# Optimization experiments

Hardware: AMD Instinct MI355X
Metric: run time of the kernel (lower is better)

The kernel has to match this reference:

```python
"""Hybrid bidirectional encoder trunk: 2 layers with parallel head groups, then a final RMSNorm.

Input  x: (BATCH, SEQ, D_MODEL) float32.  Output: (BATCH, SEQ, D_MODEL).
Each layer: RMSNorm, then one combined input projection whose columns are split among three
head groups that all read the same normalised input:
  A) differential attention (4 heads, two softmax maps per head, learned lambda, shared T5 bias)
  B) bidirectional multi-scale retention in chunkwise-recurrent form (4 heads, forward and
     backward scans with separate learned decays, summed)
  C) multi-scale centred pooling mixer (4 channel groups, windows 2/4/8/16, cumulative-sum
     mean minus token, per-group linear map, per-channel scale).
Every group is multiplied by its own SiLU gate path, the three groups are concatenated and
mapped back by one output projection, then added to the residual stream.
"""
import math
import jax, jax.numpy as jnp
from jax import lax
import numpy as np

D_MODEL = 1024
BATCH = 16
SEQ = 2048
DEPTH = 2

D_BRANCH = 512
D_MIX = 3 * D_BRANCH
A_HEADS = 4
A_QK_DIM = 64
A_V_DIM = 2 * A_QK_DIM
A_QK_COLS = A_HEADS * 2 * A_QK_DIM
A_V_COLS = A_HEADS * A_V_DIM
B_HEADS = 4
B_QK_DIM = 64
B_V_DIM = 128
B_QK_COLS = B_HEADS * B_QK_DIM
B_V_COLS = B_HEADS * B_V_DIM
RET_CHUNK = 128
ROPE_BASE = 10000.0
C_GROUPS = 4
C_GROUP_DIM = D_BRANCH // C_GROUPS
POOL_WINDOWS = (2, 4, 8, 16)
NUM_BUCKETS = 32
MAX_DISTANCE = 128
Q_BLOCK = 128
EPS = 1e-6
COLUMN_SIZES = (A_QK_COLS, A_QK_COLS, A_V_COLS, D_BRANCH,
                B_QK_COLS, B_QK_COLS, B_V_COLS, D_BRANCH,
                D_BRANCH, D_BRANCH)
D_IN = 2 * A_QK_COLS + A_V_COLS + 2 * B_QK_COLS + B_V_COLS + 4 * D_BRANCH


def rmsnorm(x, w):
    xf = x.astype(jnp.float32)
    y = xf * lax.rsqrt(jnp.mean(xf * xf, axis=-1, keepdims=True) + EPS)
    return (y * w.astype(jnp.float32)).astype(x.dtype)


def t5_bucket(rel):
    half = NUM_BUCKETS // 2
    max_exact = half // 2
    ret = jnp.where(rel > 0, half, 0)
    n = jnp.abs(rel)
    nf = jnp.maximum(n, 1).astype(jnp.float32)
    large = max_exact + (jnp.log(nf / max_exact) / math.log(MAX_DISTANCE / max_exact)
                         * (half - max_exact)).astype(jnp.int32)
    large = jnp.minimum(large, half - 1)
    return ret + jnp.where(n < max_exact, n, large)


def diff_attention(q, k, v, rel_bias, lam, lam_init, subln_w):
    B_, S_ = q.shape[0], q.shape[1]
    nb = S_ // Q_BLOCK
    scale = A_QK_DIM ** -0.5
    k_pos = jnp.arange(S_, dtype=jnp.int32)
    qb = q.reshape(B_, nb, Q_BLOCK, A_HEADS, 2, A_QK_DIM).transpose(1, 0, 2, 3, 4, 5)
    bias_table = rel_bias.astype(jnp.float32)

    def block(args):
        q_blk, i = args
        q_pos = i * Q_BLOCK + jnp.arange(Q_BLOCK, dtype=jnp.int32)
        bias = bias_table[t5_bucket(k_pos[None, :] - q_pos[:, None])]
        bias = bias.transpose(2, 0, 1)[None, :, None]
        logits = jnp.einsum('bqhmd,bkhmd->bhmqk', q_blk, k).astype(jnp.float32) * scale + bias
        p = jax.nn.softmax(logits, axis=-1)
        attn = p[:, :, 0] - lam * p[:, :, 1]
        return jnp.einsum('bhqk,bkhd->bqhd', attn.astype(v.dtype), v)

    o = lax.map(block, (qb, jnp.arange(nb, dtype=jnp.int32)))
    o = o.transpose(1, 0, 2, 3, 4).reshape(B_, S_, A_HEADS, A_V_DIM)
    o = rmsnorm(o, subln_w) * (1.0 - lam_init)
    return o.reshape(B_, S_, A_V_COLS)


def rotary(t):
    S_, d = t.shape[1], t.shape[-1]
    half = d // 2
    theta = 1.0 / (ROPE_BASE ** jnp.linspace(0.0, 1.0, half, dtype=jnp.float32))
    ang = jnp.arange(S_, dtype=jnp.float32)[:, None] * theta[None, :]
    cos = jnp.cos(ang)[None, :, None, :]
    sin = jnp.sin(ang)[None, :, None, :]
    t1, t2 = t[..., :half], t[..., half:]
    return jnp.concatenate([t1 * cos - t2 * sin, t1 * sin + t2 * cos], axis=-1)


def retention_dir(q, k, v, log_gamma, strict):
    B_, H, S_, dk = q.shape
    dv = v.shape[-1]
    C = RET_CHUNK
    nc = S_ // C
    idx = jnp.arange(C, dtype=jnp.float32)
    diff = idx[:, None] - idx[None, :]
    mask = (diff > 0) if strict else (diff >= 0)
    decay_intra = jnp.where(mask[None], jnp.exp(log_gamma[:, None, None] * jnp.maximum(diff, 0.0)[None]), 0.0)
    q_dec = jnp.exp(log_gamma[:, None] * (idx + 1.0)[None])[:, :, None]
    k_dec = jnp.exp(log_gamma[:, None] * (C - 1.0 - idx)[None])[:, :, None]
    chunk_dec = jnp.exp(log_gamma * C)[:, None, None]
    qc = q.reshape(B_, H, nc, C, dk).transpose(2, 0, 1, 3, 4)
    kc = k.reshape(B_, H, nc, C, dk).transpose(2, 0, 1, 3, 4)
    vc = v.reshape(B_, H, nc, C, dv).transpose(2, 0, 1, 3, 4)

    def step(R, inp):
        qi, ki, vi = inp
        inner = jnp.einsum('bhnd,bhmd->bhnm', qi, ki) * decay_intra
        out = (jnp.einsum('bhnm,bhmv->bhnv', inner, vi)
               + jnp.einsum('bhnd,bhdv->bhnv', qi * q_dec, R))
        R = R * chunk_dec + jnp.einsum('bhmd,bhmv->bhdv', ki * k_dec, vi)
        return R, out

    R0 = jnp.zeros((B_, H, dk, dv), jnp.float32)
    _, o = lax.scan(step, R0, (qc, kc, vc))
    return o.transpose(1, 2, 0, 3, 4).reshape(B_, H, S_, dv)


def retention(q, k, v, decay_logit):
    B_, S_ = q.shape[0], q.shape[1]
    qf = rotary(q.astype(jnp.float32))
    kf = rotary(k.astype(jnp.float32)) * (B_QK_DIM ** -0.5)
    qf = qf.transpose(0, 2, 1, 3)
    kf = kf.transpose(0, 2, 1, 3)
    vf = v.astype(jnp.float32).transpose(0, 2, 1, 3)
    log_gamma = jax.nn.log_sigmoid(decay_logit.astype(jnp.float32))
    fwd = retention_dir(qf, kf, vf, log_gamma[0], False)
    bwd = retention_dir(jnp.flip(qf, 2), jnp.flip(kf, 2), jnp.flip(vf, 2), log_gamma[1], True)
    o = fwd + jnp.flip(bwd, 2)
    o = o * lax.rsqrt(jnp.mean(o * o, axis=-1, keepdims=True) + EPS)
    return o.transpose(0, 2, 1, 3).reshape(B_, S_, B_V_COLS).astype(v.dtype)


def multiscale_pool(u, pool_w, pool_scale):
    B_, S_ = u.shape[0], u.shape[1]
    uf = u.astype(jnp.float32)
    cs = jnp.concatenate([jnp.zeros_like(uf[:, :1]), jnp.cumsum(uf, axis=1)], axis=1)
    pos = jnp.arange(S_, dtype=jnp.int32)
    outs = []
    for g, w in enumerate(POOL_WINDOWS):
        lo_c, hi_c = g * C_GROUP_DIM, (g + 1) * C_GROUP_DIM
        lo = jnp.clip(pos - w // 2, 0, S_)
        hi = jnp.clip(pos + (w - w // 2), 0, S_)
        window_sum = cs[:, hi, lo_c:hi_c] - cs[:, lo, lo_c:hi_c]
        count = (hi - lo).astype(jnp.float32)[None, :, None]
        outs.append(window_sum / count - uf[:, :, lo_c:hi_c])
    pooled = jnp.stack(outs, axis=2)
    y = jnp.einsum('bsgc,gcd->bsgd', pooled, pool_w.astype(jnp.float32)).reshape(B_, S_, D_BRANCH)
    return (y * pool_scale.astype(jnp.float32)).astype(u.dtype)


def hybrid_layer(x, layer_idx, norm_w, w_in, diff_lambda, diff_subln_w, ret_decay_logit,
                 pool_w, pool_scale, w_out, rel_bias):
    B_, S_ = x.shape[0], x.shape[1]
    h = rmsnorm(x, norm_w)
    proj = jnp.einsum('bsd,de->bse', h, w_in)
    splits = [int(s) for s in np.cumsum(COLUMN_SIZES)[:-1]]
    aq, ak, av, ag, bq, bk, bv, bg, cu, cg = jnp.split(proj, splits, axis=-1)

    lam_init = 0.8 - 0.6 * math.exp(-0.3 * layer_idx)
    lf = diff_lambda.astype(jnp.float32)
    lam = jnp.exp(jnp.sum(lf[0] * lf[1])) - jnp.exp(jnp.sum(lf[2] * lf[3])) + lam_init
    o_a = diff_attention(aq.reshape(B_, S_, A_HEADS, 2, A_QK_DIM),
                         ak.reshape(B_, S_, A_HEADS, 2, A_QK_DIM),
                         av.reshape(B_, S_, A_HEADS, A_V_DIM),
                         rel_bias, lam, lam_init, diff_subln_w)
    o_a = o_a * jax.nn.silu(ag)

    o_b = retention(bq.reshape(B_, S_, B_HEADS, B_QK_DIM),
                    bk.reshape(B_, S_, B_HEADS, B_QK_DIM),
                    bv.reshape(B_, S_, B_HEADS, B_V_DIM),
                    ret_decay_logit)
    o_b = o_b * jax.nn.silu(bg)

    o_c = multiscale_pool(cu, pool_w, pool_scale) * jax.nn.silu(cg)

    mixed = jnp.concatenate([o_a, o_b, o_c], axis=-1)
    return x + jnp.einsum('bse,ed->bsd', mixed, w_out)


def setup_inputs(seed: int = 0) -> dict:
    key = jax.random.key(seed)
    ks = jax.random.split(key, 11)
    x = jax.random.normal(ks[0], (BATCH, SEQ, D_MODEL), jnp.float32)
    norm_w = 1.0 + 0.05 * jax.random.normal(ks[1], (DEPTH, D_MODEL), jnp.float32)
    w_in = jax.random.normal(ks[2], (DEPTH, D_MODEL, D_IN), jnp.float32) * D_MODEL ** -0.5
    diff_lambda = 0.1 * jax.random.normal(ks[3], (DEPTH, 4, A_QK_DIM), jnp.float32)
    diff_subln_w = 1.0 + 0.05 * jax.random.normal(ks[4], (DEPTH, A_V_DIM), jnp.float32)
    e = jnp.stack([5.0 + jnp.arange(B_HEADS, dtype=jnp.float32),
                   5.5 + jnp.arange(B_HEADS, dtype=jnp.float32)])
    ret_decay_logit = (jnp.log(jnp.power(2.0, e) - 1.0)[None]
                       + 0.05 * jax.random.normal(ks[5], (DEPTH, 2, B_HEADS), jnp.float32))
    pool_w = jax.random.normal(ks[6], (DEPTH, C_GROUPS, C_GROUP_DIM, C_GROUP_DIM), jnp.float32) * C_GROUP_DIM ** -0.5
    pool_scale = 0.5 + 0.1 * jax.random.normal(ks[7], (DEPTH, D_BRANCH), jnp.float32)
    w_out = jax.random.normal(ks[8], (DEPTH, D_MIX, D_MODEL), jnp.float32) * D_MIX ** -0.5
    rel_bias = 0.1 * jax.random.normal(ks[9], (NUM_BUCKETS, A_HEADS), jnp.float32)
    final_norm_w = 1.0 + 0.05 * jax.random.normal(ks[10], (D_MODEL,), jnp.float32)
    return {'x': x, 'norm_w': norm_w, 'w_in': w_in, 'diff_lambda': diff_lambda,
            'diff_subln_w': diff_subln_w, 'ret_decay_logit': ret_decay_logit,
            'pool_w': pool_w, 'pool_scale': pool_scale, 'w_out': w_out,
            'rel_bias': rel_bias, 'final_norm_w': final_norm_w}


def reference(x, norm_w, w_in, diff_lambda, diff_subln_w, ret_decay_logit,
              pool_w, pool_scale, w_out, rel_bias, final_norm_w):
    h = x
    for l in range(DEPTH):
        h = hybrid_layer(h, l, norm_w[l], w_in[l], diff_lambda[l], diff_subln_w[l],
                         ret_decay_logit[l], pool_w[l], pool_scale[l], w_out[l], rel_bias)
    return rmsnorm(h, final_norm_w)
```

## Files before the change

### kernel.hip

```cpp
#include <hip/hip_runtime.h>
#include <hip/hip_cooperative_groups.h>
#include <cstdint>
#include <cstdio>
namespace cg = cooperative_groups;

constexpr int BATCH = 16, SEQ = 2048, DM = 1024, T = BATCH * SEQ;
constexpr int DIN = 4608, DMIX = 1536;
constexpr int C_AQ = 0, C_AK = 512, C_AV = 1024, C_AG = 1536, C_BQ = 2048, C_BK = 2304, C_BV = 2560, C_BG = 3072, C_CU = 3584, C_CG = 4096;
constexpr float EPS = 1e-6f;
constexpr int WGM_P1 = 4;
constexpr int NT = 512;
constexpr int LDS_BYTES = 163840;

typedef unsigned short bf16_t;
__device__ __forceinline__ bf16_t f2bf(float f) { unsigned u = __float_as_uint(f); u += 0x7fffu + ((u >> 16) & 1u); return (bf16_t)(u >> 16); }
__device__ __forceinline__ float bf2f(bf16_t b) { return __uint_as_float(((unsigned)b) << 16); }
__device__ __forceinline__ float bfr(float f) { return bf2f(f2bf(f)); }
__device__ __forceinline__ float silu(float v) { return v * __builtin_amdgcn_rcpf(1.f + __builtin_amdgcn_exp2f(v * -1.4426950408889634f)); }
__device__ __forceinline__ unsigned pk2(float lo, float hi) { return (unsigned)f2bf(lo) | ((unsigned)f2bf(hi) << 16); }

constexpr size_t MiB = 1u << 20;
constexpr size_t WS_CONST = 768 * 1024;
constexpr size_t WS_CNT = 49152;
constexpr size_t WS_PCNT = 16384;
constexpr size_t WS_SLOT = 1 * MiB + 131072;
constexpr size_t WS_BIAS = 1 * MiB;
constexpr size_t WS_RSS0 = 2 * MiB;
constexpr size_t WS_RSS1 = 2 * MiB + 512 * 1024;
constexpr size_t WS_ROT = 3 * MiB;
constexpr size_t WS_WIN = 4 * MiB;
constexpr size_t WS_WOUT = 22 * MiB;
constexpr size_t WS_XB = 32 * MiB;
constexpr size_t WS_PROJ = 96 * MiB;
constexpr size_t WS_MIX = 384 * MiB;

struct Params {
    const float *x, *norm_w, *w_in, *diff_lambda, *subln, *decay, *pool_w, *pool_scale, *w_out, *rel_bias, *fnw;
    float* out; unsigned char* ws; int use_cg_sync; int pad_;
};
__device__ __forceinline__ void dma16(const void* base, unsigned voff, unsigned ldsaddr) {
    asm volatile("s_mov_b32 m0, %2\n\ts_nop 0\n\tglobal_load_lds_dwordx4 %0, %1" :: "v"(voff), "s"(base), "s"(ldsaddr) : "memory", "m0");
}

#define LAS __attribute__((address_space(3)))
#define XB_TMO      128
#define XB_XCNT(j)  (256  + 64 * (j))
#define XB_XSUB(j)  (1280 + 64 * (j))
#define XB_XGEN(j)  (2304 + 64 * (j))
#define XB_TOP      3328
#define XB_TOPGEN   3392
#define XCD_BAR_WORDS 3456
#define XB_SPIN_CAP (1u << 18)

__device__ __forceinline__ unsigned xb_ld(unsigned* p)              { return __hip_atomic_load(p, __ATOMIC_RELAXED, __HIP_MEMORY_SCOPE_AGENT); }
__device__ __forceinline__ unsigned xb_add(unsigned* p, unsigned v) { return __hip_atomic_fetch_add(p, v, __ATOMIC_RELAXED, __HIP_MEMORY_SCOPE_AGENT); }
__device__ __forceinline__ unsigned xb_xcc_id() { return (unsigned)__builtin_amdgcn_s_getreg((3 << 11) | 20) & 0xFu; }
#define XB_SPIN(cond, bar) do { unsigned _sp = 0; while (cond) { __builtin_amdgcn_s_sleep(1); \
    if ((++_sp & 255u) == 0u) { if (xb_ld(&(bar)[XB_TMO])) break; if (_sp > XB_SPIN_CAP) { atomicAdd(&(bar)[XB_TMO], 1u); break; } } } } while (0)

struct XcdBarrier {
    unsigned* bar; unsigned x;
    volatile LAS unsigned* st;
};

__device__ __forceinline__ XcdBarrier xcd_barrier_post(unsigned* bar, volatile LAS unsigned* st) {
    XcdBarrier b; b.bar = bar; b.x = xb_xcc_id(); b.st = st;
    if (threadIdx.x == 0) (void)xb_add(&bar[XB_XCNT(b.x)], 1u);
    return b;
}
__device__ __forceinline__ void xcd_barrier_complete(unsigned* bar, unsigned x, unsigned& nloc, unsigned& nx) {
    const unsigned G = gridDim.x * gridDim.y * gridDim.z;
    unsigned sum, cnt, mine, sp = 0u;
    for (;;) {
        sum = 0u; cnt = 0u; mine = 0u;
#pragma unroll
        for (unsigned j = 0; j < 16; ++j) { const unsigned c = xb_ld(&bar[XB_XCNT(j)]); sum += c; cnt += (c > 0u) ? 1u : 0u; mine = (j == x) ? c : mine; }
        if (sum == G) break;
        __builtin_amdgcn_s_sleep(1);
        if ((++sp & 255u) == 0u) { if (xb_ld(&bar[XB_TMO])) break; if (sp > XB_SPIN_CAP) { atomicAdd(&bar[XB_TMO], 1u); break; } }
    }
    nloc = mine > 0u ? mine : 1u; nx = cnt > 0u ? cnt : 1u;
}

__device__ __forceinline__ void xcd_barrier(const XcdBarrier& b) {
    asm volatile("s_waitcnt vmcnt(0)" ::: "memory");
    __syncthreads();
    if (threadIdx.x == 0) {
        unsigned* bar = b.bar;
        unsigned bx_ = b.x; asm volatile("" : "+s"(bx_));
        __builtin_amdgcn_s_waitcnt(0);
        unsigned nloc = b.st[0], nx = b.st[1];
        if (nloc == 0u) { xcd_barrier_complete(bar, bx_, nloc, nx); b.st[0] = nloc; b.st[1] = nx; }
        const unsigned old = xb_add(&bar[XB_XSUB(bx_)], 1u);
        const unsigned gen = old / nloc;
        if (old + 1u == (gen + 1u) * nloc) {
            __builtin_amdgcn_fence(__ATOMIC_RELEASE, "agent");
            asm volatile("s_waitcnt vmcnt(0)" ::: "memory");
            const unsigned og = xb_add(&bar[XB_TOP], 1u);
            const unsigned tg = og / nx;
            if (og + 1u == (tg + 1u) * nx) xb_add(&bar[XB_TOPGEN], 1u);
            else XB_SPIN(xb_ld(&bar[XB_TOPGEN]) == tg, bar);
            __builtin_amdgcn_fence(__ATOMIC_ACQUIRE, "agent");
            xb_add(&bar[XB_XGEN(bx_)], 1u);
            asm volatile("s_waitcnt vmcnt(0)" ::: "memory");
        } else {
            XB_SPIN(xb_ld(&bar[XB_XGEN(bx_)]) == gen, bar);
            __builtin_amdgcn_fence(__ATOMIC_ACQUIRE, "agent");
            asm volatile("s_waitcnt vmcnt(0)" ::: "memory");
        }
    }
    __syncthreads();
}

namespace pg8 {
#define PG8_LAS __attribute__((address_space(3)))
typedef unsigned short bf16_t;
typedef short bf16x8 __attribute__((ext_vector_type(8)));
typedef float f32x4 __attribute__((ext_vector_type(4)));
typedef unsigned u32x4 __attribute__((ext_vector_type(4)));
constexpr int BM = 256, BK = 64, HALF = 128, HTB = HALF * BK * 2  , STAGE_BYTES = 8 * HTB, NXCD = 8, WGM = 8;

__host__ __device__ __forceinline__ int lds_byte(int r, int c) { const int st = (r >> 4) * 2 + (c >> 5), rr = r & 15, cc = c & 31, ob = rr * 64 + cc * 2; return st * 1024 + (ob ^ (((ob >> 9) & 1) << 5)); }
__host__ __device__ __forceinline__ void stage_rc(int b, int& R, int& C) { const int st = b / 1024, sb = b % 1024, swz = sb ^ (((sb >> 9) & 1) << 5); R = (st >> 1) * 16 + swz / 64; C = (st & 1) * 32 + (swz % 64) / 2; }
__host__ __device__ __forceinline__ int perm32(int rho) { const int n = rho >> 4, i = rho & 15; return 8 * (i >> 2) + 4 * n + (i & 3); }

struct Unit { int pm, pn; };
struct Gemm { const bf16_t* A; const bf16_t* Bt; int M, N, K; };

struct StaticOrder {
    int nM, nN, nwg, G, c, wgm;
    __host__ __device__ void init(int M, int N, int G_, int c_, int wgm_ = WGM) { nM = M / BM; nN = N / BM; nwg = nM * nN; G = G_; c = c_; wgm = wgm_; }
    __host__ __device__ bool next(int i, Unit& u) const {
        const long L = (long)i * G + c; if (L >= nwg) return false;
        int wgid = (int)L; { const int q = nwg / NXCD, r = nwg % NXCD, xcd = wgid % NXCD, off = wgid / NXCD; wgid = (xcd < r ? xcd * (q + 1) : r * (q + 1) + (xcd - r) * q) + off; }
        const int nig = wgm * nN, gid = wgid / nig, fm = gid * wgm, gsz = (nM - fm) < wgm ? (nM - fm) : wgm;
        u.pm = fm + ((wgid % nig) % gsz); u.pn = (wgid % nig) / gsz; return true;
    }
    __device__ __forceinline__ void a_ready(const Unit&) const {}
    __device__ __forceinline__ void done(const Unit&) const {}
};


__device__ __forceinline__ unsigned cvt_pk_bf16(float lo, float hi) { unsigned r; asm volatile("v_cvt_pk_bf16_f32 %0, %1, %2" : "=v"(r) : "v"(lo), "v"(hi)); return r; }
typedef float f32x2 __attribute__((ext_vector_type(2)));

template <class Epi, class Sched, bool ALIGN_EPI = false, bool SP2 = false>
__device__ __forceinline__ void gemm_phase(PG8_LAS unsigned char* lds, const Gemm g, const Sched& S, const Epi& E) {
    int tid_ = threadIdx.x; asm volatile("" : "+v"(tid_)); const int tid = tid_, wid = __builtin_amdgcn_readfirstlane(tid >> 6), lane = tid & 63, wr = wid >> 2, wc = wid & 3, fr = lane & 15, fq = lane >> 4;
    const int K = g.K, nt = K / BK;
    unsigned voffA[2], voffB[2];
#pragma unroll
    for (int i = 0; i < 2; ++i) { int R, C; stage_rc(tid * 16 + i * 8192, R, C); const int Rb = Epi::PERM ? ((R & ~31) + perm32(R & 31)) : R;
        voffA[i] = (unsigned)(R * K + C) * 2u; voffB[i] = (unsigned)(Rb * K + C) * 2u; }
    const size_t kstep = (size_t)(BK * 2);
    const size_t hstep = (size_t)HALF * K * 2;
    const size_t tstep = 2 * hstep;
    const unsigned ldsw = (unsigned)wid * 1024u;
    const int aoff = lds_byte(wr * 64 + fr, fq * 8), boff = lds_byte(wc * 32 + fr, fq * 8);
#define PG8_SA(b, h) (((b) * 2 + (h)) * HTB)
#define PG8_SB(b, h) ((4 + (b) * 2 + (h)) * HTB)
#define PG8_STAGE(bufoff, gbase, voff) do { _Pragma("unroll") for (int _i = 0; _i < 2; ++_i) \
        dma16((gbase), (voff)[_i], (unsigned)(size_t)(lds + (bufoff) + ldsw + _i * 8192)); } while (0)
#define PG8_LDA(dst, b, h) do { _Pragma("unroll") for (int m = 0; m < 4; ++m) _Pragma("unroll") for (int k = 0; k < 2; ++k) dst[m][k] = *(const PG8_LAS bf16x8*)(lds + PG8_SA(b, h) + aoff + m * 2048 + k * 1024); } while (0)
#define PG8_LDB(dst, b, h) do { _Pragma("unroll") for (int n = 0; n < 2; ++n) _Pragma("unroll") for (int k = 0; k < 2; ++k) dst[n][k] = *(const PG8_LAS bf16x8*)(lds + PG8_SB(b, h) + boff + n * 2048 + k * 1024); } while (0)
#define PG8_MMA(ai, bj, At, Bt) do { __builtin_amdgcn_s_setprio(1); _Pragma("unroll") for (int m = 0; m < 4; ++m) _Pragma("unroll") for (int n = 0; n < 2; ++n) _Pragma("unroll") for (int k = 0; k < 2; ++k) \
        acc[ai][bj][m][n] = __builtin_amdgcn_mfma_f32_16x16x32_bf16(Bt[n][k], At[m][k], acc[ai][bj][m][n], 0, 0, 0); __builtin_amdgcn_s_setprio(0); } while (0)
#define PG8_WAIT_V(n) asm volatile("s_waitcnt vmcnt(" #n ")" ::: "memory")
#define PG8_WAIT_L(n) asm volatile("s_waitcnt lgkmcnt(" #n ")" ::: "memory")
#define PG8_BAR __builtin_amdgcn_s_barrier()
#define PG8_SCHED __builtin_amdgcn_sched_barrier(0)
    Unit cur, nxt; int ui = 0;
    if (!S.next(0, cur)) return;
    f32x4 acc[2][2][4][2];
#pragma unroll
    for (int a = 0; a < 2; ++a)
#pragma unroll
        for (int b = 0; b < 2; ++b)
#pragma unroll
            for (int m = 0; m < 4; ++m)
#pragma unroll
                for (int n = 0; n < 2; ++n) acc[a][b][m][n] = (f32x4){0.f, 0.f, 0.f, 0.f};
    bf16x8 At[4][2], B0[2][2], B1[2][2];
    const char* cA = (const char*)g.A + (size_t)cur.pm * tstep; const char* cB = (const char*)g.Bt + (size_t)cur.pn * tstep;
    S.a_ready(cur);
    if constexpr (SP2) {
        PG8_STAGE(PG8_SB(0, 0), cB, voffB); PG8_STAGE(PG8_SB(0, 1), cB + hstep, voffB); PG8_STAGE(PG8_SA(0, 0), cA, voffA); PG8_STAGE(PG8_SA(0, 1), cA + hstep, voffA);
        if (wr == 1) PG8_BAR;
        PG8_WAIT_V(2); PG8_BAR;
        PG8_STAGE(PG8_SB(1, 0), cB + kstep, voffB); PG8_STAGE(PG8_SA(1, 0), cA + kstep, voffA); PG8_STAGE(PG8_SB(1, 1), cB + hstep + kstep, voffB);
        PG8_WAIT_V(6); PG8_BAR;
    } else {
        PG8_STAGE(PG8_SB(0, 0), cB, voffB); PG8_STAGE(PG8_SA(0, 0), cA, voffA); PG8_STAGE(PG8_SB(0, 1), cB + hstep, voffB); PG8_STAGE(PG8_SA(0, 1), cA + hstep, voffA);
        if (wr == 1) PG8_BAR;
        PG8_WAIT_V(4); PG8_BAR;
        PG8_STAGE(PG8_SB(1, 0), cB + kstep, voffB); PG8_STAGE(PG8_SA(1, 0), cA + kstep, voffA); PG8_STAGE(PG8_SB(1, 1), cB + hstep + kstep, voffB);
        PG8_WAIT_V(6); PG8_BAR;
    }
    for (;;) {
        const bool has_next = S.next(ui + 1, nxt);
        const char* nA = has_next ? (const char*)g.A + (size_t)nxt.pm * tstep : cA; const char* nB = has_next ? (const char*)g.Bt + (size_t)nxt.pn * tstep : cB;
        for (int t = 0; t < nt; t += 2) {
            const bool last = (t == nt - 2);
            const char* a1 = cA + (size_t)(t + 1) * kstep;
            const char* a2 = last ? nA : cA + (size_t)(t + 2) * kstep; const char* b2 = last ? nB : cB + (size_t)(t + 2) * kstep;
            const char* a3 = a2 + kstep; const char* b3 = b2 + kstep;
            if (last && has_next) S.a_ready(nxt);
            if constexpr (SP2) {
            PG8_LDB(B0, 0, 0); PG8_LDB(B1, 0, 1); PG8_SCHED; PG8_LDA(At, 0, 0); PG8_STAGE(PG8_SA(1, 1), a1 + hstep, voffA);
            PG8_WAIT_V(8); PG8_WAIT_L(0); PG8_BAR; PG8_MMA(0, 0, At, B0); PG8_MMA(0, 1, At, B1); PG8_BAR; PG8_SCHED;
            PG8_LDA(At, 0, 1); PG8_STAGE(PG8_SB(0, 0), b2, voffB); PG8_STAGE(PG8_SB(0, 1), b2 + hstep, voffB); PG8_STAGE(PG8_SA(0, 0), a2, voffA);
            PG8_WAIT_V(8); PG8_WAIT_L(0); PG8_BAR; PG8_MMA(1, 0, At, B0); PG8_MMA(1, 1, At, B1); PG8_BAR; PG8_SCHED;
            PG8_LDB(B0, 1, 0); PG8_LDB(B1, 1, 1); PG8_SCHED; PG8_LDA(At, 1, 0); PG8_STAGE(PG8_SA(0, 1), a2 + hstep, voffA);
            PG8_WAIT_V(8); PG8_WAIT_L(0); PG8_BAR; PG8_MMA(0, 0, At, B0); PG8_MMA(0, 1, At, B1); PG8_BAR; PG8_SCHED;
            PG8_LDA(At, 1, 1); PG8_STAGE(PG8_SB(1, 0), b3, voffB); PG8_STAGE(PG8_SB(1, 1), b3 + hstep, voffB); PG8_STAGE(PG8_SA(1, 0), a3, voffA);
            PG8_WAIT_V(8); PG8_WAIT_L(0); PG8_BAR; PG8_MMA(1, 0, At, B0); PG8_MMA(1, 1, At, B1); PG8_BAR; PG8_SCHED;
            } else {
            PG8_LDB(B0, 0, 0); PG8_SCHED; PG8_LDA(At, 0, 0); PG8_STAGE(PG8_SA(1, 1), a1 + hstep, voffA);
            PG8_WAIT_L(8); PG8_BAR; PG8_WAIT_L(0); PG8_MMA(0, 0, At, B0); PG8_BAR; PG8_SCHED;
            PG8_LDB(B1, 0, 1); PG8_STAGE(PG8_SB(0, 0), b2, voffB);
            PG8_BAR; PG8_WAIT_L(0); PG8_MMA(0, 1, At, B1); PG8_BAR;
            PG8_LDA(At, 0, 1); PG8_STAGE(PG8_SA(0, 0), a2, voffA);
            PG8_BAR; PG8_WAIT_L(0); PG8_MMA(1, 0, At, B0); PG8_BAR; PG8_SCHED;
            PG8_STAGE(PG8_SB(0, 1), b2 + hstep, voffB);
            PG8_WAIT_V(6); PG8_BAR; PG8_MMA(1, 1, At, B1); PG8_BAR;
            PG8_LDB(B0, 1, 0); PG8_SCHED; PG8_LDA(At, 1, 0); PG8_STAGE(PG8_SA(0, 1), a2 + hstep, voffA);
            PG8_WAIT_L(8); PG8_BAR; PG8_WAIT_L(0); PG8_MMA(0, 0, At, B0); PG8_BAR; PG8_SCHED;
            PG8_LDB(B1, 1, 1); PG8_STAGE(PG8_SB(1, 0), b3, voffB);
            PG8_BAR; PG8_WAIT_L(0); PG8_MMA(0, 1, At, B1); PG8_BAR;
            PG8_LDA(At, 1, 1); PG8_STAGE(PG8_SA(1, 0), a3, voffA);
            PG8_BAR; PG8_WAIT_L(0); PG8_MMA(1, 0, At, B0); PG8_BAR; PG8_SCHED;
            PG8_STAGE(PG8_SB(1, 1), b3 + hstep, voffB);
            PG8_WAIT_V(6); PG8_BAR; PG8_MMA(1, 1, At, B1); PG8_BAR;
            }
        }
        if constexpr (ALIGN_EPI) { if (wr == 0) PG8_BAR; }
        if constexpr (!Epi::AFTER_DRAIN) { E(acc, cur, wr, wc, fr, fq); S.done(cur); }
        if (!has_next) break;
#pragma unroll
        for (int a = 0; a < 2; ++a)
#pragma unroll
            for (int b = 0; b < 2; ++b)
#pragma unroll
                for (int m = 0; m < 4; ++m)
#pragma unroll
                    for (int n = 0; n < 2; ++n) acc[a][b][m][n] = (f32x4){0.f, 0.f, 0.f, 0.f};
        cur = nxt; cA = nA; cB = nB; ++ui;
        if constexpr (ALIGN_EPI) { if (wr == 1) PG8_BAR; }
    }
    PG8_WAIT_V(0);
    if constexpr (!ALIGN_EPI) { if (wr == 0) PG8_BAR; }
    PG8_BAR;
    if constexpr (Epi::AFTER_DRAIN) { E.fused(acc, cur, wr, wc, fr, fq, lds, wid, lane); S.done(cur); }
#undef PG8_SA
#undef PG8_SB
#undef PG8_STAGE
#undef PG8_LDA
#undef PG8_LDB
#undef PG8_MMA
#undef PG8_WAIT_V
#undef PG8_WAIT_L
#undef PG8_BAR
#undef PG8_SCHED
}
}

template <int LD> __device__ __forceinline__ void epi_put16(const pg8::u32x4& wa, const pg8::u32x4& wb, bf16_t* gbase, PG8_LAS unsigned char* sc, int fr, int fq, int lane) {
    *(PG8_LAS pg8::u32x4*)(sc + fr * 128 + ((fq ^ (fr & 7)) * 16)) = wa;
    *(PG8_LAS pg8::u32x4*)(sc + fr * 128 + (((4 + fq) ^ (fr & 7)) * 16)) = wb;
    asm volatile("s_waitcnt lgkmcnt(0)" ::: "memory");
    const int rr = lane >> 3, c = lane & 7;
    const pg8::u32x4 x0 = *(const PG8_LAS pg8::u32x4*)(sc + rr * 128 + ((c ^ (rr & 7)) * 16)), x1 = *(const PG8_LAS pg8::u32x4*)(sc + (rr + 8) * 128 + ((c ^ (rr & 7)) * 16));
    asm volatile("s_waitcnt lgkmcnt(0)" ::: "memory");
    *(pg8::u32x4*)(gbase + (size_t)rr * LD + c * 8) = x0; *(pg8::u32x4*)(gbase + (size_t)(rr + 8) * LD + c * 8) = x1;
}
__device__ __forceinline__ void epi_put32(const pg8::f32x4& va, const pg8::f32x4& vb, float* gbase, PG8_LAS unsigned char* sc, int fr, int fq, int lane) {
    *(PG8_LAS pg8::f32x4*)(sc + fr * 128 + (((2 * fq) ^ (fr & 7)) * 16)) = va;
    *(PG8_LAS pg8::f32x4*)(sc + fr * 128 + (((2 * fq + 1) ^ (fr & 7)) * 16)) = vb;
    asm volatile("s_waitcnt lgkmcnt(0)" ::: "memory");
    const int rr = lane >> 3, c = lane & 7;
    const pg8::f32x4 x0 = *(const PG8_LAS pg8::f32x4*)(sc + rr * 128 + ((c ^ (rr & 7)) * 16)), x1 = *(const PG8_LAS pg8::f32x4*)(sc + (rr + 8) * 128 + ((c ^ (rr & 7)) * 16));
    asm volatile("s_waitcnt lgkmcnt(0)" ::: "memory");
    *(pg8::f32x4*)(gbase + (size_t)rr * DM + c * 4) = x0; *(pg8::f32x4*)(gbase + (size_t)(rr + 8) * DM + c * 4) = x1;
}
struct EpiProj {
    static constexpr bool PERM = true, AFTER_DRAIN = false;
    bf16_t* O; const float* rowss; const float2* rot; PG8_LAS unsigned char* xs;
    __device__ __forceinline__ void operator()(const pg8::f32x4 (&acc)[2][2][4][2], const pg8::Unit& u, int wr, int wc, int fr, int fq) const {
        const int lane = fq * 16 + fr;
        PG8_LAS unsigned char* sc = xs + (wr * 4 + wc) * 2048;
        const int rowb = u.pm * 256 + wr * 64, colb = u.pn * 256 + wc * 64;
        const bool rotary = (u.pn == 8 || u.pn == 9);
        const bool gatep = (u.pn == 6 || u.pn == 7 || u.pn == 12 || u.pn == 13 || u.pn == 16 || u.pn == 17);
        float rsv[8];
#pragma unroll
        for (int i = 0; i < 8; ++i) rsv[i] = rowss[rowb + (i >> 2) * 128 + (i & 3) * 16 + fr];
#pragma unroll
        for (int ai = 0; ai < 2; ++ai)
#pragma unroll
            for (int m = 0; m < 4; ++m) {
                const int row = rowb + ai * 128 + m * 16 + fr;
                const float rs = rsqrtf(rsv[ai * 4 + m] * (1.f / DM) + EPS);
                pg8::f32x4 a0 = acc[ai][0][m][0] * rs, a1 = acc[ai][0][m][1] * rs, b0 = acc[ai][1][m][0] * rs, b1 = acc[ai][1][m][1] * rs;
                if (gatep) {
#pragma unroll
                    for (int j = 0; j < 4; ++j) { a0[j] = silu(a0[j]); a1[j] = silu(a1[j]); b0[j] = silu(b0[j]); b1[j] = silu(b1[j]); }
                }
                pg8::u32x4 w1, w2;
                if (rotary) {
                    const pg8::f32x4* cs = (const pg8::f32x4*)(rot + (size_t)(row & (SEQ - 1)) * 32 + 8 * fq);
                    const pg8::f32x4 c01 = cs[0], c23 = cs[1], c45 = cs[2], c67 = cs[3];
                    w1.x = pg8::cvt_pk_bf16(a0[0] * c01[0] - b0[0] * c01[1], a0[1] * c01[2] - b0[1] * c01[3]); w2.x = pg8::cvt_pk_bf16(a0[0] * c01[1] + b0[0] * c01[0], a0[1] * c01[3] + b0[1] * c01[2]);
                    w1.y = pg8::cvt_pk_bf16(a0[2] * c23[0] - b0[2] * c23[1], a0[3] * c23[2] - b0[3] * c23[3]); w2.y = pg8::cvt_pk_bf16(a0[2] * c23[1] + b0[2] * c23[0], a0[3] * c23[3] + b0[3] * c23[2]);
                    w1.z = pg8::cvt_pk_bf16(a1[0] * c45[0] - b1[0] * c45[1], a1[1] * c45[2] - b1[1] * c45[3]); w2.z = pg8::cvt_pk_bf16(a1[0] * c45[1] + b1[0] * c45[0], a1[1] * c45[3] + b1[1] * c45[2]);
                    w1.w = pg8::cvt_pk_bf16(a1[2] * c67[0] - b1[2] * c67[1], a1[3] * c67[2] - b1[3] * c67[3]); w2.w = pg8::cvt_pk_bf16(a1[2] * c67[1] + b1[2] * c67[0], a1[3] * c67[3] + b1[3] * c67[2]);
                } else {
                    w1.x = pg8::cvt_pk_bf16(a0[0], a0[1]); w1.y = pg8::cvt_pk_bf16(a0[2], a0[3]); w1.z = pg8::cvt_pk_bf16(a1[0], a1[1]); w1.w = pg8::cvt_pk_bf16(a1[2], a1[3]);
                    w2.x = pg8::cvt_pk_bf16(b0[0], b0[1]); w2.y = pg8::cvt_pk_bf16(b0[2], b0[3]); w2.z = pg8::cvt_pk_bf16(b1[0], b1[1]); w2.w = pg8::cvt_pk_bf16(b1[2], b1[3]);
                }
                epi_put16<DIN>(w1, w2, O + (size_t)(rowb + ai * 128 + m * 16) * DIN + colb, sc, fr, fq, lane);
            }
    }
};
template <int MODE> struct EpiOut {
    static constexpr bool PERM = true, AFTER_DRAIN = false;
    float* out; bf16_t* xb; float* rss; PG8_LAS unsigned char* xs;
    __device__ __forceinline__ void operator()(const pg8::f32x4 (&acc)[2][2][4][2], const pg8::Unit& u, int wr, int wc, int fr, int fq) const {
        const int lane = fq * 16 + fr;
        PG8_LAS unsigned char* sc = xs + (wr * 4 + wc) * 2048;
        const int rowb = u.pm * 256 + wr * 64, colb = u.pn * 256 + wc * 64;
        pg8::u32x4 xrv[8][2];
#pragma unroll
        for (int i = 0; i < 8; ++i)
#pragma unroll
            for (int bj = 0; bj < 2; ++bj) xrv[i][bj] = *(const pg8::u32x4*)(xb + (size_t)(rowb + (i >> 2) * 128 + (i & 3) * 16 + fr) * DM + colb + 8 * fq + bj * 32);
#pragma unroll
        for (int ai = 0; ai < 2; ++ai)
#pragma unroll
            for (int m = 0; m < 4; ++m) {
                const int row = rowb + ai * 128 + m * 16 + fr;
                float ss = 0.f; pg8::u32x4 w[2]; pg8::f32x4 v[2][2];
#pragma unroll
                for (int bj = 0; bj < 2; ++bj) {
                    const pg8::u32x4 xr = xrv[ai * 4 + m][bj];
                    pg8::f32x4 v0 = acc[ai][bj][m][0], v1 = acc[ai][bj][m][1];
                    v0[0] += __uint_as_float(xr.x << 16); v0[1] += __uint_as_float(xr.x & 0xffff0000u); v0[2] += __uint_as_float(xr.y << 16); v0[3] += __uint_as_float(xr.y & 0xffff0000u);
                    v1[0] += __uint_as_float(xr.z << 16); v1[1] += __uint_as_float(xr.z & 0xffff0000u); v1[2] += __uint_as_float(xr.w << 16); v1[3] += __uint_as_float(xr.w & 0xffff0000u);
                    v[bj][0] = v0; v[bj][1] = v1;
                    if (MODE == 0) {
                        w[bj].x = pg8::cvt_pk_bf16(v0[0], v0[1]); w[bj].y = pg8::cvt_pk_bf16(v0[2], v0[3]); w[bj].z = pg8::cvt_pk_bf16(v1[0], v1[1]); w[bj].w = pg8::cvt_pk_bf16(v1[2], v1[3]);
                        const float r0 = __uint_as_float(w[bj].x << 16), r1 = __uint_as_float(w[bj].x & 0xffff0000u), r2 = __uint_as_float(w[bj].y << 16), r3 = __uint_as_float(w[bj].y & 0xffff0000u);
                        const float r4 = __uint_as_float(w[bj].z << 16), r5 = __uint_as_float(w[bj].z & 0xffff0000u), r6 = __uint_as_float(w[bj].w << 16), r7 = __uint_as_float(w[bj].w & 0xffff0000u);
                        ss += (r0 * r0 + r1 * r1) + (r2 * r2 + r3 * r3) + (r4 * r4 + r5 * r5) + (r6 * r6 + r7 * r7);
                    }
                }
                if (MODE == 0) {
                    epi_put16<DM>(w[0], w[1], xb + (size_t)(rowb + ai * 128 + m * 16) * DM + colb, sc, fr, fq, lane);
                    ss += __shfl_xor(ss, 16); ss += __shfl_xor(ss, 32); if (fq == 0) atomicAdd(rss + row, ss);
                } else {
#pragma unroll
                    for (int bj = 0; bj < 2; ++bj) epi_put32(v[bj][0], v[bj][1], out + (size_t)(rowb + ai * 128 + m * 16) * DM + colb + bj * 32, sc, fr, fq, lane);
                }
            }
    }
};
struct EpiOutFinal {
    static constexpr bool PERM = true, AFTER_DRAIN = false;
    float* out; const bf16_t* xb; const float* fnw; float* slots; unsigned* cnt; PG8_LAS unsigned char* xl; PG8_LAS unsigned char* xs;
    __device__ __forceinline__ void operator()(const pg8::f32x4 (&acc_)[2][2][4][2], const pg8::Unit& u, int wr, int wc, int fr, int fq) const {
        pg8::f32x4 (&acc)[2][2][4][2] = const_cast<pg8::f32x4 (&)[2][2][4][2]>(acc_);
        int tid_ = threadIdx.x; asm volatile("" : "+v"(tid_));
        const int tid = tid_, lane = tid & 63, wid = __builtin_amdgcn_readfirstlane(tid >> 6);
        PG8_LAS float* Pl = (PG8_LAS float*)xl; PG8_LAS float* Sl = (PG8_LAS float*)(xl + 4096); PG8_LAS unsigned* flag = (PG8_LAS unsigned*)(xl + 5120);
        const int row0 = u.pm * 256 + wr * 64 + fr, col0 = u.pn * 256 + wc * 64 + 8 * fq;
        PG8_LAS unsigned char* sc = xs + (wr * 4 + wc) * 2048;
#pragma unroll
        for (int ai = 0; ai < 2; ++ai)
#pragma unroll
            for (int m = 0; m < 4; ++m) {
                const size_t off = (size_t)(row0 + ai * 128 + m * 16) * DM + col0;
                float ss = 0.f;
#pragma unroll
                for (int bj = 0; bj < 2; ++bj) {
                    const pg8::u32x4 xr = *(const pg8::u32x4*)(xb + off + bj * 32);
                    pg8::f32x4& v0 = acc[ai][bj][m][0]; pg8::f32x4& v1 = acc[ai][bj][m][1];
                    v0[0] += __uint_as_float(xr.x << 16); v0[1] += __uint_as_float(xr.x & 0xffff0000u); v0[2] += __uint_as_float(xr.y << 16); v0[3] += __uint_as_float(xr.y & 0xffff0000u);
                    v1[0] += __uint_as_float(xr.z << 16); v1[1] += __uint_as_float(xr.z & 0xffff0000u); v1[2] += __uint_as_float(xr.w << 16); v1[3] += __uint_as_float(xr.w & 0xffff0000u);
                    ss += (v0[0] * v0[0] + v0[1] * v0[1]) + (v0[2] * v0[2] + v0[3] * v0[3]) + (v1[0] * v1[0] + v1[1] * v1[1]) + (v1[2] * v1[2] + v1[3] * v1[3]);
                }
                ss += __shfl_xor(ss, 16); ss += __shfl_xor(ss, 32);
                if (fq == 0) Pl[(ai * 128 + wr * 64 + m * 16 + fr) * 4 + wc] = ss;
            }
        asm volatile("s_waitcnt lgkmcnt(0)\n\ts_barrier" ::: "memory");
        if (tid < 256) {
            const float s = (Pl[tid * 4] + Pl[tid * 4 + 1]) + (Pl[tid * 4 + 2] + Pl[tid * 4 + 3]);
            __hip_atomic_store(slots + ((size_t)(u.pm * 256 + tid) * 4 + u.pn), s, __ATOMIC_RELAXED, __HIP_MEMORY_SCOPE_AGENT);
        }
        asm volatile("s_waitcnt vmcnt(0)" ::: "memory");
        if (lane == 0) __hip_atomic_fetch_add(cnt + 64 * u.pm, 1u, __ATOMIC_RELAXED, __HIP_MEMORY_SCOPE_AGENT);
        if (wid == 0) {
            unsigned sp = 0;
            while ((unsigned)__builtin_amdgcn_readfirstlane(__hip_atomic_load(cnt + 64 * u.pm, __ATOMIC_RELAXED, __HIP_MEMORY_SCOPE_AGENT)) < 32u && ++sp < (1u << 22)) __builtin_amdgcn_s_sleep(1);
            __builtin_amdgcn_fence(__ATOMIC_ACQUIRE, "agent");
            if (lane == 0) flag[0] = sp;
        }
        asm volatile("s_waitcnt vmcnt(0) lgkmcnt(0)\n\ts_barrier" ::: "memory");
        if (tid < 256) {
            const float* sl = slots + (size_t)(u.pm * 256 + tid) * 4; float t = 0.f;
#pragma unroll
            for (int k = 0; k < 4; ++k) t += __hip_atomic_load(sl + k, __ATOMIC_RELAXED, __HIP_MEMORY_SCOPE_AGENT);
            Sl[tid] = rsqrtf(t * (1.f / DM) + EPS);
        }
        asm volatile("s_waitcnt vmcnt(0) lgkmcnt(0)\n\ts_barrier" ::: "memory");
        pg8::f32x4 w0[2], w1[2];
#pragma unroll
        for (int bj = 0; bj < 2; ++bj) { w0[bj] = *(const pg8::f32x4*)(fnw + col0 + bj * 32); w1[bj] = *(const pg8::f32x4*)(fnw + col0 + bj * 32 + 4); }
        const int lane_ = fq * 16 + fr;
#pragma unroll
        for (int ai = 0; ai < 2; ++ai)
#pragma unroll
            for (int m = 0; m < 4; ++m) {
                const int rl = ai * 128 + wr * 64 + m * 16 + fr; const float rs = Sl[rl];
#pragma unroll
                for (int bj = 0; bj < 2; ++bj)
                    epi_put32(acc[ai][bj][m][0] * rs * w0[bj], acc[ai][bj][m][1] * rs * w1[bj], out + (size_t)(u.pm * 256 + ai * 128 + wr * 64 + m * 16) * DM + u.pn * 256 + wc * 64 + bj * 32, sc, fr, fq, lane_);
            }
    }
};

__device__ __forceinline__ void ph_bias_table(const float* rel_bias, float* tbl, int gtid, int gsize) {
    for (int i = gtid; i < 4096; i += gsize) {
        int rel = i - 2048;
        int ret = rel > 0 ? 16 : 0;
        int n = rel < 0 ? -rel : rel;
        float nf = (float)(n > 1 ? n : 1);
        float lg = logf(nf / 8.0f) / 2.7725887298583984f * 8.0f;
        int large = 8 + (int)lg;
        if (large > 15) large = 15;
        int b = ret + (n < 8 ? n : large);
        for (int h = 0; h < 4; ++h) tbl[h * 4096 + i] = rel_bias[b * 4 + h] * 1.4426950408889634f;
    }
}
__device__ __forceinline__ void p0_transpose_item(const float* W, const float* sc, int K, int N, bf16_t* WT, LAS float* scr, int item, int lane, int nlim, float nscale, bool perm) {
    const int nblk = N / 32, kb = item / nblk, nb = item % nblk, k0 = 64 * kb, n0 = 32 * nb; const float ns = n0 < nlim ? nscale : 1.f;
    int n0o = n0; if (perm) { const int tb = n0 & ~255, rel = n0 & 255; n0o = tb + ((rel >> 5) & 1) * 128 + (rel >> 6) * 32; }
    float v[32];
#pragma unroll
    for (int i = 0; i < 32; ++i) v[i] = W[(size_t)(k0 + 2 * i + (lane >> 5)) * N + n0 + (lane & 31)];
    if (sc) {
#pragma unroll
        for (int i = 0; i < 32; ++i) v[i] *= sc[k0 + 2 * i + (lane >> 5)] * ns;
    }
#pragma unroll
    for (int i = 0; i < 32; ++i) scr[(2 * i + (lane >> 5)) * 33 + (lane & 31)] = v[i];
    asm volatile("s_waitcnt lgkmcnt(0)" ::: "memory");
    const int c = lane & 7;
#pragma unroll
    for (int j = 0; j < 4; ++j) { const int n = (lane >> 3) + 8 * j; const LAS float* s = scr + (8 * c) * 33 + n;
        uint4 o; o.x = pk2(s[0 * 33], s[1 * 33]); o.y = pk2(s[2 * 33], s[3 * 33]); o.z = pk2(s[4 * 33], s[5 * 33]); o.w = pk2(s[6 * 33], s[7 * 33]);
        *(uint4*)(WT + (size_t)(n0o + n) * K + k0 + 8 * c) = o; }
    asm volatile("s_waitcnt lgkmcnt(0)" ::: "memory");
}
__device__ __forceinline__ void ph_prologue(const Params& P, float* lds) {
    unsigned char* ws = P.ws;
    int tid_ = threadIdx.x; asm volatile("" : "+v"(tid_));
    const int lane = tid_ & 63, wave = tid_ >> 6;
    const int gw = blockIdx.x * (NT / 64) + wave, ngw = gridDim.x * (NT / 64);
    if (blockIdx.x == 0 && tid_ < 18) {
        float* ct = (float*)(ws + WS_CONST);
        if (tid_ < 16) ct[tid_] = -log1pf(expf(-P.decay[tid_])) * 1.4426950408889634f;
        else { const int l = tid_ - 16; const float* dl = P.diff_lambda + l * 256; float s01 = 0.f, s23 = 0.f;
            for (int d = 0; d < 64; ++d) { s01 += dl[d] * dl[64 + d]; s23 += dl[128 + d] * dl[192 + d]; }
            ct[16 + l] = expf(s01) - expf(s23) + (l == 0 ? 0.2f : 0.35550907f); }
    }
    ph_bias_table(P.rel_bias, (float*)(ws + WS_BIAS), blockIdx.x * NT + tid_, gridDim.x * NT);
    {
        float2* rot = (float2*)(ws + WS_ROT);
        for (int i = blockIdx.x * NT + tid_; i < SEQ * 32; i += gridDim.x * NT) {
            const int pr = i & 31, pos = i >> 5;
            const float theta = 1.0f / powf(10000.0f, (float)pr / 31.0f);
            const float ang = (float)pos * theta;
            rot[i] = make_float2(cosf(ang), sinf(ang));
        }
    }
    LAS float* scr = (LAS float*)lds + wave * (64 * 33);
    constexpr int I_IN = (DM / 64) * (DIN / 32), I_OUT = (DMIX / 64) * (DM / 32);
    constexpr int I_PW = (128 / 64) * (128 / 32);
    for (int it = gw; it < 8 * I_PW; it += ngw) { const int mtx = it / I_PW; p0_transpose_item(P.pool_w + (size_t)mtx * 128 * 128, nullptr, 128, 128, (bf16_t*)(ws + (28u << 20)) + (size_t)mtx * 128 * 128, scr, it % I_PW, lane, 0, 1.f, false); }
    for (int it = gw; it < 2 * (I_IN + I_OUT); it += ngw) {
        int r = it;
        if (r < 2 * I_IN) { const int l = r / I_IN; r -= l * I_IN; p0_transpose_item(P.w_in + (size_t)l * DM * DIN, P.norm_w + l * DM, DM, DIN, (bf16_t*)(ws + WS_WIN) + (size_t)l * DIN * DM, scr, r, lane, 512, 0.125f * 1.4426950408889634f, true); }
        else { r -= 2 * I_IN; const int l = r / I_OUT; r -= l * I_OUT; p0_transpose_item(P.w_out + (size_t)l * DMIX * DM, nullptr, DMIX, DM, (bf16_t*)(ws + WS_WOUT) + (size_t)l * DM * DMIX, scr, r, lane, 0, 1.f, true); }
    }
    float* rss0 = (float*)(ws + WS_RSS0); float* rss1 = (float*)(ws + WS_RSS1); bf16_t* xb = (bf16_t*)(ws + WS_XB);
    for (int row0 = gw * 4; row0 < T; row0 += ngw * 4) {
        float4 v[4][4];
#pragma unroll
        for (int q = 0; q < 4; ++q) { const float4* p = (const float4*)(P.x + (size_t)(row0 + q) * DM);
#pragma unroll
            for (int j = 0; j < 4; ++j) v[q][j] = p[lane + 64 * j]; }
#pragma unroll
        for (int q = 0; q < 4; ++q) {
            uint2* o = (uint2*)(xb + (size_t)(row0 + q) * DM);
            float s = 0.f;
#pragma unroll
            for (int j = 0; j < 4; ++j) { const float4 t = v[q][j]; s += t.x * t.x + t.y * t.y + t.z * t.z + t.w * t.w; uint2 w; w.x = pk2(t.x, t.y); w.y = pk2(t.z, t.w); o[lane + 64 * j] = w; }
#pragma unroll
            for (int of = 32; of > 0; of >>= 1) s += __shfl_xor(s, of);
            if (lane == 0) { rss0[row0 + q] = s; rss1[row0 + q] = 0.f; }
        }
    }
}

__device__ __forceinline__ void ph_final_norm(float* x, const float* w) {
    int tid_ = threadIdx.x; asm volatile("" : "+v"(tid_));
    const int lane = tid_ & 63, gw = blockIdx.x * (NT / 64) + (tid_ >> 6), ngw = gridDim.x * (NT / 64);
    for (int row = gw; row < T; row += ngw) {
        float4* p = (float4*)(x + (size_t)row * DM);
        float4 v[4]; float s = 0.f;
        for (int j = 0; j < 4; ++j) { v[j] = p[lane + 64 * j]; s += v[j].x * v[j].x + v[j].y * v[j].y + v[j].z * v[j].z + v[j].w * v[j].w; }
        for (int o = 32; o > 0; o >>= 1) s += __shfl_xor(s, o);
        const float r = rsqrtf(s * (1.f / DM) + EPS);
        for (int j = 0; j < 4; ++j) { float4 ww = ((const float4*)w)[lane + 64 * j]; float4 o4; o4.x = v[j].x * r * ww.x; o4.y = v[j].y * r * ww.y; o4.z = v[j].z * r * ww.z; o4.w = v[j].w * r * ww.w; p[lane + 64 * j] = o4; }
    }
}


namespace att {
#define ATT_LAS __attribute__((address_space(3)))
typedef short bf16x8 __attribute__((ext_vector_type(8)));
typedef short s16x4 __attribute__((ext_vector_type(4)));
typedef float f32x16 __attribute__((ext_vector_type(16)));
typedef ATT_LAS unsigned char* ldsp;
typedef unsigned u32x4 __attribute__((ext_vector_type(4)));
__device__ __forceinline__ int crow(int reg, int hh) { return (reg & 3) + 8 * (reg >> 2) + 4 * hh; }
__device__ __forceinline__ s16x4 vtr(ldsp p) { return __builtin_bit_cast(s16x4, __builtin_amdgcn_ds_read_tr16_b64_v4i16((ATT_LAS s16x4*)p)); }
typedef float f32x2_t __attribute__((ext_vector_type(2))); typedef __bf16 bf16x2_t __attribute__((ext_vector_type(2)));
__device__ __forceinline__ unsigned cvtpk(float lo, float hi) { f32x2_t v = {lo, hi}; bf16x2_t b = __builtin_convertvector(v, bf16x2_t); return __builtin_bit_cast(unsigned, b); }
#define ATT_MFMA(a, b, c) __builtin_amdgcn_mfma_f32_32x32x16_bf16((a), (b), (c), 0, 0, 0)

constexpr float ATT_THR = 6.0f;
__device__ __forceinline__ float max3f(float a, float b, float c) { float r; asm("v_max3_f32 %0, %1, %2, %3" : "=v"(r) : "v"(a), "v"(b), "v"(c)); return r; }
__device__ __forceinline__ float rowmax32(const f32x16& p0, const f32x16& p1) {
    float a = max3f(p0[0], p0[1], p1[0]), b = max3f(p0[2], p0[3], p1[1]); a = max3f(a, p1[2], p1[3]);
#pragma unroll
    for (int i = 4; i < 16; i += 4) { a = max3f(a, p0[i], p0[i + 1]); b = max3f(b, p0[i + 2], p0[i + 3]); a = max3f(a, p1[i], p1[i + 1]); b = max3f(b, p1[i + 2], p1[i + 3]); }
    float m = max3f(a, b, b);
    auto rr = __builtin_amdgcn_permlane32_swap(__float_as_uint(m), __float_as_uint(m), false, false);
    return max3f(__uint_as_float(rr[0]), __uint_as_float(rr[1]), m);
}

#define ATT_WAIT_BAR(N) asm volatile("s_waitcnt vmcnt(" #N ") lgkmcnt(0)\n\ts_barrier" ::: "memory")
#define ATT_ISSUE_K(pb, t) do { _Pragma("unroll") for (int i_ = 0; i_ < 2; ++i_) dma16((pb), ksrc[i_] + (unsigned)(t) * (128u * DIN), (unsigned)(size_t)(lds + KR + ((t) & 3) * 16384 + wid * 2048 + i_ * 1024)); } while (0)
#define ATT_ISSUE_V(pb, t) do { _Pragma("unroll") for (int i_ = 0; i_ < 2; ++i_) dma16((pb), vsrc[i_] + (unsigned)(t) * (128u * DIN), (unsigned)(size_t)(lds + VR + ((t) & 3) * 16384 + wid * 2048 + i_ * 1024)); } while (0)
#define ATT_LANE_SETUP() \
    int tid_ = threadIdx.x; asm volatile("" : "+v"(tid_)); \
    const int tid = tid_, lane = tid & 63, wid = __builtin_amdgcn_readfirstlane(tid >> 6), r = lane & 31, hh = lane >> 5; \
    const int mp = wid & 1, qs = wid >> 1, q0 = qblk * 128 + qs * 32; \
    unsigned ksrc[2], vsrc[2]; \
    _Pragma("unroll") for (int i = 0; i < 2; ++i) { \
        const int krow = 8 * wid + 4 * i + (lane >> 4), kc = (lane & 15) ^ (krow & 15); \
        ksrc[i] = 2u * (unsigned)(krow * DIN + C_AK + h * 128 + kc * 8); \
        const int vrow = 8 * wid + ((lane >> 2) & 7), vc = 4 * (2 * i + (lane >> 5)) + (lane & 3); \
        vsrc[i] = 2u * (unsigned)(vrow * DIN + C_AV + h * 128 + vc * 8); }
template <int TRAIL>
__device__ __forceinline__ void attn_run(ldsp lds, int i_lo, int i_hi, int xg  , int qblk, const bf16_t* __restrict__ proj, const float* __restrict__ tbl2, float lam, int layer, const float* __restrict__ subln_w, bf16_t* __restrict__ mixed) {
    if (i_lo >= i_hi) return;
    const int h = xg & 3;
    constexpr int NTILE = SEQ / 64;
    constexpr int KR = 0, VR = 65536, TBO = 131072, XB = 133120;
    __syncthreads();
    {
        ATT_LANE_SETUP();
        (void)r; (void)hh; (void)mp; (void)q0;
        const float tv = tbl2[h * 4096 + 2048 - 256 + tid]; ATT_LAS float* tbw = (ATT_LAS float*)(lds + TBO); tbw[tid] = tv;
        const bf16_t* pb0 = proj + (size_t)((i_lo * 16 + xg) >> 2) * SEQ * DIN;
        ATT_ISSUE_K(pb0, 0); ATT_ISSUE_V(pb0, 0); ATT_ISSUE_K(pb0, 1); ATT_ISSUE_V(pb0, 1);
    }
#define ATT_SIDE(t) (((t) * 64 + 63 - q0 <= -128) ? 0 : (((t) * 64 - (q0 + 31) >= 128) ? 2 : 1))
#define ATT_QK(P0, P1, t) do { const ldsp kp_ = lds + ((t) & 3) * 16384 + kbase; \
        f32x16 cin_; { const float c_ = (ATT_SIDE(t) == 2 ? bias_pos : bias_neg) - mref; _Pragma("unroll") for (int i_ = 0; i_ < 16; ++i_) cin_[i_] = c_; } \
        _Pragma("unroll") for (int s_ = 0; s_ < 4; ++s_) { const int co_ = ((mp * 8 + 2 * s_ + hh) ^ kx) * 16; \
            const bf16x8 ka_ = *(const ATT_LAS bf16x8*)(kp_ + co_), kb_ = *(const ATT_LAS bf16x8*)(kp_ + 8192 + co_); \
            if (s_ == 0) { P0 = ATT_MFMA(ka_, qf[0], cin_); P1 = ATT_MFMA(kb_, qf[0], cin_); } else { P0 = ATT_MFMA(ka_, qf[s_], P0); P1 = ATT_MFMA(kb_, qf[s_], P1); } } } while (0)
#define ATT_NEARFIX(P0, P1, t) do { if (ATT_SIDE(t) == 1) { const int rb_ = (t) * 64 - (q0 + r) + 256 + 4 * hh; \
            _Pragma("unroll") for (int i_ = 0; i_ < 16; ++i_) { const int k_ = rb_ + (i_ & 3) + 8 * (i_ >> 2); P0[i_] += tb[k_] - bias_neg; P1[i_] += tb[k_ + 32] - bias_neg; } } } while (0)
#define ATT_SB() __builtin_amdgcn_sched_barrier(0)
#define ATT_KRD(s_, half_) (*(const ATT_LAS bf16x8*)(kp_ + (half_) * 8192 + ((mp * 8 + 2 * (s_) + hh) ^ kx) * 16))
#define ATT_VRD(DST, j_) do { const s16x4 lo_ = vtr(vp_ + (2 * ((j_) >> 2)) * 2048 + ((j_) & 3) * 512), hi_ = vtr(vp_ + (2 * ((j_) >> 2) + 1) * 2048 + ((j_) & 3) * 512); \
        DST = (bf16x8){lo_[0], lo_[1], lo_[2], lo_[3], hi_[0], hi_[1], hi_[2], hi_[3]}; } while (0)
#define ATT_EXP8(P, i0) do { _Pragma("unroll") for (int i_ = (i0); i_ < (i0) + 8; ++i_) P[i_] = __builtin_amdgcn_exp2f(P[i_]); } while (0)
#define ATT_PACK(DST, P, i0) do { u32x4 wv_; _Pragma("unroll") for (int j_ = 0; j_ < 4; ++j_) wv_[j_] = cvtpk(P[(i0) + 2 * j_], P[(i0) + 2 * j_ + 1]); DST = __builtin_bit_cast(bf16x8, wv_); } while (0)
#define ATT_SUM8(P, i0) do { _Pragma("unroll") for (int i_ = (i0); i_ < (i0) + 8; ++i_) l += P[i_]; } while (0)
#define ATT_KPRE(tq) do { const ldsp kp_ = lds + ((tq) & 3) * 16384 + kbase; ka0_ = ATT_KRD(0, 0); kb0_ = ATT_KRD(0, 1); ka1_ = ATT_KRD(1, 0); kb1_ = ATT_KRD(1, 1); } while (0)
#define ATT_QKEXP(PC0, PC1, PN0, PN1, tq, tv, KPRE) do { \
        const ldsp kp_ = lds + ((tq) & 3) * 16384 + kbase; const ldsp vp_ = lds + ((tv) & 3) * 16384 + vbase; \
        { const float c_ = (ATT_SIDE(tq) == 2 ? bias_pos : bias_neg) - mref; if (__any(c_ != ccur_)) { ccur_ = c_; _Pragma("unroll") for (int i_ = 0; i_ < 16; ++i_) cin_[i_] = c_; } } \
        if (!(KPRE)) { ka0_ = ATT_KRD(0, 0); kb0_ = ATT_KRD(0, 1); ka1_ = ATT_KRD(1, 0); kb1_ = ATT_KRD(1, 1); } \
        ATT_SB(); \
        ATT_EXP8(PC0, 0); \
        ATT_SB(); \
        PN0 = ATT_MFMA(ka0_, qf[0], cin_); PN1 = ATT_MFMA(kb0_, qf[0], cin_); ka0_ = ATT_KRD(2, 0); kb0_ = ATT_KRD(2, 1); ATT_EXP8(PC0, 8); \
        ATT_SB(); \
        PN0 = ATT_MFMA(ka1_, qf[1], PN0); PN1 = ATT_MFMA(kb1_, qf[1], PN1); ka1_ = ATT_KRD(3, 0); kb1_ = ATT_KRD(3, 1); ATT_EXP8(PC1, 0); \
        ATT_SB(); \
        PN0 = ATT_MFMA(ka0_, qf[2], PN0); PN1 = ATT_MFMA(kb0_, qf[2], PN1); ATT_VRD(vf0_, 0); ATT_VRD(vf1_, 1); ATT_EXP8(PC1, 8); \
        ATT_SB(); \
        PN0 = ATT_MFMA(ka1_, qf[3], PN0); PN1 = ATT_MFMA(kb1_, qf[3], PN1); ATT_VRD(vf2_, 2); ATT_VRD(vf3_, 3); ATT_PACK(pk0_, PC0, 0); ATT_SUM8(PC0, 0); \
        ATT_SB(); } while (0)
#define ATT_PV4(g_, PKCUR, NEXTWORK) do { \
        o[0] = ATT_MFMA(vf0_, PKCUR, o[0]); if ((g_) < 3) ATT_VRD(vf0_, 4 * (g_) + 4); NEXTWORK; ATT_SB(); \
        o[1] = ATT_MFMA(vf1_, PKCUR, o[1]); if ((g_) < 3) ATT_VRD(vf1_, 4 * (g_) + 5); ATT_SB(); \
        o[2] = ATT_MFMA(vf2_, PKCUR, o[2]); if ((g_) < 3) ATT_VRD(vf2_, 4 * (g_) + 6); ATT_SB(); \
        o[3] = ATT_MFMA(vf3_, PKCUR, o[3]); if ((g_) < 3) ATT_VRD(vf3_, 4 * (g_) + 7); ATT_SB(); } while (0)
#define ATT_PVBLOCK(PC0, PC1, tv, RMWORK, TAILWORK) do { const ldsp vp_ = lds + ((tv) & 3) * 16384 + vbase; bf16x8 pk1_; __builtin_amdgcn_s_setprio(1); \
        ATT_PV4(0, pk0_, do { ATT_PACK(pk1_, PC0, 8); ATT_SUM8(PC0, 8); } while (0)); \
        ATT_PV4(1, pk1_, do { ATT_PACK(pk0_, PC1, 0); ATT_SUM8(PC1, 0); } while (0)); \
        ATT_PV4(2, pk0_, do { ATT_PACK(pk1_, PC1, 8); ATT_SUM8(PC1, 8); RMWORK; } while (0)); \
        ATT_PV4(3, pk1_, TAILWORK); __builtin_amdgcn_s_setprio(0); } while (0)
#define ATT_RESCALE(P0, P1) do { \
        if (__any(mt_ > ATT_THR)) { const float dl_ = mt_ > ATT_THR ? mt_ : 0.f; const float f_ = __builtin_amdgcn_exp2f(-dl_); mref += dl_; l *= f_; \
            _Pragma("unroll") for (int d_ = 0; d_ < 4; ++d_) _Pragma("unroll") for (int i_ = 0; i_ < 16; ++i_) o[d_][i_] *= f_; \
            _Pragma("unroll") for (int i_ = 0; i_ < 16; ++i_) { P0[i_] -= dl_; P1[i_] -= dl_; } } } while (0)
#define ATT_DMA(t) do { if ((t) + 2 < NTILE) ATT_ISSUE_V(pbat, (t) + 2); if ((t) + 4 < NTILE) ATT_ISSUE_K(pbat, (t) + 4); } while (0)
#define ATT_CLOSE(t) do { if ((t) + 4 < NTILE) ATT_WAIT_BAR(6); else if ((t) + 4 == NTILE) ATT_WAIT_BAR(4); else if ((t) + 3 == NTILE) ATT_WAIT_BAR(2); else ATT_WAIT_BAR(0); } while (0)
#define ATT_STEP_L(PC0, PC1, PN0, PN1, t) do { float mt_ = 0.f; \
        ATT_DMA(t); \
        ATT_QKEXP(PC0, PC1, PN0, PN1, (t) + 1, t, false); \
        if ((t) + 1 < NTILE) ATT_NEARFIX(PN0, PN1, (t) + 1); \
        ATT_PVBLOCK(PC0, PC1, t, mt_ = rowmax32(PN0, PN1), (void)0); \
        if ((t) + 1 < NTILE) ATT_RESCALE(PN0, PN1); \
        ATT_CLOSE(t); } while (0)
#define ATT_STEP_T(PP0, PP1, PC0, PC1, t) do { float mt_ = 0.f; \
        if ((t) > 0) { ATT_NEARFIX(PC0, PC1, t); ATT_PVBLOCK(PP0, PP1, (t) - 1, mt_ = rowmax32(PC0, PC1), ATT_KPRE((t) + 1)); ATT_RESCALE(PC0, PC1); } else ATT_KPRE((t) + 1); \
        ATT_DMA(t);                                                \
        ATT_QKEXP(PC0, PC1, PP0, PP1, (t) + 1, t, true);          \
        ATT_CLOSE(t); } while (0)
    bf16x8 qf[4];
    {
        ATT_LANE_SETUP();
        (void)ksrc; (void)vsrc;
        const bf16_t* qp = proj + ((size_t)((i_lo * 16 + xg) >> 2) * SEQ + q0 + r) * DIN + C_AQ + h * 128 + mp * 64 + hh * 8;
#pragma unroll
        for (int s = 0; s < 4; ++s) qf[s] = *(const bf16x8*)(qp + 16 * s);
    }
    for (int it = i_lo; it < i_hi; ++it) {
        ATT_LANE_SETUP();
        const int b = (it * 16 + xg) >> 2;
        const size_t tok0 = (size_t)b * SEQ;
        const bf16_t* pbat = proj + tok0 * DIN;
        const ATT_LAS float* tb = (const ATT_LAS float*)(lds + TBO);
        const int kbase = KR + r * 256, kx = r & 15;
        const int vbase = VR + (4 * hh + ((lane & 15) >> 2)) * 64 + ((lane >> 4) & 1) * 32 + (lane & 3) * 8;
        asm volatile("s_waitcnt lgkmcnt(0)\n\ts_barrier" ::: "memory");
        ATT_ISSUE_K(pbat, 2); ATT_ISSUE_K(pbat, 3);
        ATT_WAIT_BAR(10);
        const float bias_neg = tb[0], bias_pos = tb[511];
        f32x16 o[4];
#pragma unroll
        for (int d = 0; d < 4; ++d)
#pragma unroll
            for (int i = 0; i < 16; ++i) o[d][i] = 0.f;
        float mref = 0.f, l = 0.f;
        f32x16 pA0, pA1, pB0, pB1;
        ATT_QK(pA0, pA1, 0); ATT_NEARFIX(pA0, pA1, 0);
        { const float m0 = rowmax32(pA0, pA1); mref = m0;
#pragma unroll
          for (int i = 0; i < 16; ++i) { pA0[i] -= m0; pA1[i] -= m0; } }
        asm volatile("s_waitcnt lgkmcnt(0)\n\ts_barrier" ::: "memory");
        bf16x8 vf0_, vf1_, vf2_, vf3_, pk0_, ka0_, kb0_, ka1_, kb1_;
        f32x16 cin_; float ccur_ = __builtin_nanf("");
        if constexpr (TRAIL == 0) {
            for (int t = 0; t < NTILE; t += 2) {
                ATT_STEP_L(pA0, pA1, pB0, pB1, t);
                ATT_STEP_L(pB0, pB1, pA0, pA1, t + 1);
            }
        } else {
            for (int t = 0; t < NTILE; t += 2) {
                ATT_STEP_T(pB0, pB1, pA0, pA1, t);
                ATT_STEP_T(pA0, pA1, pB0, pB1, t + 1);
            }
            { float mt_ = 0.f; (void)mt_; ATT_PVBLOCK(pB0, pB1, NTILE - 1, (void)0, (void)0); }
        }
        __builtin_amdgcn_s_setprio(0);
        if (it + 1 < i_hi) { const bf16_t* pbn = proj + (size_t)(((it + 1) * 16 + xg) >> 2) * SEQ * DIN; ATT_ISSUE_K(pbn, 0); ATT_ISSUE_V(pbn, 0); ATT_ISSUE_K(pbn, 1); ATT_ISSUE_V(pbn, 1); }
#define ATT_NEXT_Q() do { if (it + 1 < i_hi) { const bf16_t* qp_ = proj + ((size_t)(((it + 1) * 16 + xg) >> 2) * SEQ + q0 + r) * DIN + C_AQ + h * 128 + mp * 64 + hh * 8; \
            _Pragma("unroll") for (int s_ = 0; s_ < 4; ++s_) qf[s_] = *(const bf16x8*)(qp_ + 16 * s_); } } while (0)
        const size_t trow = tok0 + q0 + r;
        const float ltot = l + __shfl_xor(l, 32);
        const float inv = __builtin_amdgcn_rcpf(ltot);
        ATT_LAS float* xw = (ATT_LAS float*)(lds + (qs == 0 ? KR + 3 * 16384 : qs == 1 ? KR + 2 * 16384 : qs == 2 ? VR + 2 * 16384 : XB)) + lane;
        if (mp == 1) {
            const float sc1 = lam * inv;
#pragma unroll
            for (int d = 0; d < 4; ++d)
#pragma unroll
                for (int i = 0; i < 16; ++i) xw[(d * 16 + i) * 64] = o[d][i] * sc1;
            ATT_NEXT_Q();
            asm volatile("s_waitcnt lgkmcnt(0)\n\ts_barrier" ::: "memory");
        } else {
            u32x4 gr[8];
            { const bf16_t* gsrc0 = proj + (tok0 + q0) * DIN + C_AG + h * 128;
#pragma unroll
              for (int i = 0; i < 8; ++i) { const int e = lane + 64 * i; gr[i] = *(const u32x4*)(gsrc0 + (size_t)(e >> 4) * DIN + (e & 15) * 8); } }
            asm volatile("s_waitcnt lgkmcnt(0)\n\ts_barrier" ::: "memory");
            float ss = 0.f;
#pragma unroll
            for (int d = 0; d < 4; ++d) {
#pragma unroll
                for (int i = 0; i < 16; ++i) { const float v = o[d][i] * inv - xw[(d * 16 + i) * 64]; o[d][i] = v; ss += v * v; }
                asm volatile("" ::: "memory");
            }
            ss += __shfl_xor(ss, 32);
            int ly_ = layer; asm volatile("" : "+s"(ly_));
            const float rs = rsqrtf(ss * (1.f / 128.f) + EPS) * (ly_ == 0 ? 0.8f : 0.64449093f);
            typedef unsigned u32x2 __attribute__((ext_vector_type(2)));
            const ldsp tl = (ldsp)xw - lane * 4;
            bf16_t* odst = mixed + (tok0 + q0) * DMIX + h * 128;
#pragma unroll
            for (int i = 0; i < 8; ++i) { const int e = lane + 64 * i; const ldsp gd = tl + (e >> 4) * 264 + (e & 15) * 16; *(ATT_LAS u32x2*)gd = (u32x2){gr[i][0], gr[i][1]}; *(ATT_LAS u32x2*)(gd + 8) = (u32x2){gr[i][2], gr[i][3]}; }
            ATT_NEXT_Q();
            asm volatile("s_waitcnt lgkmcnt(0)" ::: "memory");
            const ldsp tr_ = tl + r * 264 + 8 * hh;
#pragma unroll
            for (int d = 0; d < 4; ++d)
#pragma unroll
                for (int g = 0; g < 4; ++g) {
                    const int dd = d * 32 + 8 * g;
                    const u32x2 gv = *(const ATT_LAS u32x2*)(tr_ + dd * 2);
                    const float4 sw = *(const float4*)(subln_w + dd + 4 * hh);
                    const float g0 = __uint_as_float(gv.x << 16), g1 = __uint_as_float(gv.x & 0xffff0000u), g2 = __uint_as_float(gv.y << 16), g3 = __uint_as_float(gv.y & 0xffff0000u);
                    u32x2 w; w.x = pk2(o[d][4 * g] * rs * sw.x * g0, o[d][4 * g + 1] * rs * sw.y * g1); w.y = pk2(o[d][4 * g + 2] * rs * sw.z * g2, o[d][4 * g + 3] * rs * sw.w * g3);
                    *(ATT_LAS u32x2*)(tr_ + dd * 2) = w;
                }
            asm volatile("s_waitcnt lgkmcnt(0)" ::: "memory");
#pragma unroll
            for (int i = 0; i < 8; ++i) { const int e = lane + 64 * i; const ldsp od = tl + (e >> 4) * 264 + (e & 15) * 16; const u32x2 a0 = *(const ATT_LAS u32x2*)od, a1 = *(const ATT_LAS u32x2*)(od + 8);
                *(u32x4*)(odst + (size_t)(e >> 4) * DMIX + (e & 15) * 8) = (u32x4){a0.x, a0.y, a1.x, a1.y}; }
        }
    }
    asm volatile("s_waitcnt vmcnt(0)" ::: "memory");
#undef ATT_ISSUE_K
#undef ATT_WAIT_BAR
#undef ATT_ISSUE_V
#undef ATT_LANE_SETUP
#undef ATT_SIDE
#undef ATT_QK
#undef ATT_NEARFIX
#undef ATT_STEP_L
#undef ATT_STEP_T
#undef ATT_QKEXP
#undef ATT_KPRE
#undef ATT_PVBLOCK
#undef ATT_RESCALE
#undef ATT_DMA
#undef ATT_CLOSE
#undef ATT_NEXT_Q
#undef ATT_SB
#undef ATT_KRD
#undef ATT_VRD
#undef ATT_EXP8
#undef ATT_PACK
#undef ATT_SUM8
#undef ATT_PV4
}
__device__ __forceinline__ void attn_phase(ldsp lds, int i_lo, int i_hi, const bf16_t* proj, const float* tbl2, const float* diff_lambda, int layer, const float* subln_w, bf16_t* mixed) {
    asm volatile("" : "+s"(layer));
    const float lamv = diff_lambda[0];
    const float lam = __builtin_bit_cast(float, __builtin_amdgcn_readfirstlane(__builtin_bit_cast(int, lamv)));
    const int bid = blockIdx.x, xcd = bid & 7, slot = bid >> 3;
    if (__builtin_amdgcn_readfirstlane((int)threadIdx.x >> 6) >= 4) attn_run<1>(lds, i_lo, i_hi, xcd * 2 + (slot >> 4), slot & 15, proj, tbl2, lam, layer, subln_w, mixed);
    else attn_run<0>(lds, i_lo, i_hi, xcd * 2 + (slot >> 4), slot & 15, proj, tbl2, lam, layer, subln_w, mixed);
}
}

namespace ret {
using att::ldsp; using att::bf16x8; using att::s16x4; using att::f32x16; using att::u32x4; using att::vtr; using att::cvtpk; using att::crow;
constexpr size_t WS_RST = 480 * MiB;

__device__ __forceinline__ void ret_state_item(ldsp lds, int item, const bf16_t* __restrict__ proj, const float* __restrict__ decay_logit, bf16_t* __restrict__ rst, unsigned* cnt) {
    int tid_ = threadIdx.x; asm volatile("" : "+v"(tid_));
    const int tid = tid_, lane = tid & 63, wid = __builtin_amdgcn_readfirstlane(tid >> 6), r = lane & 31, hh = lane >> 5;
    const int vhalf = item & 1, dir = (item >> 1) & 1, h = (item >> 2) & 3, b = item >> 4;
    const int dblk = wid & 1, vblk = (wid >> 1) & 1;
    const float lg2 = decay_logit[dir * 4 + h];
    const float cd = __builtin_amdgcn_exp2f(lg2 * 128.f);
    const size_t tok0 = (size_t)b * SEQ;
    constexpr int KT = 0, VT = 16384, STG = 32768;
    const int m0 = tid >> 3, c8 = tid & 7;
    const unsigned gk = (unsigned)((tok0 + m0) * DIN + C_BK + h * 64 + c8 * 8), gv = (unsigned)((tok0 + m0) * DIN + C_BV + h * 128 + vhalf * 64 + c8 * 8);
    const int ldst = ((m0 >> 3) * 2 + (c8 >> 2)) * 512 + (m0 & 7) * 64 + (c8 & 3) * 16;
    const float sc0 = 0.125f * __builtin_amdgcn_exp2f(lg2 * (float)(dir == 0 ? 127 - m0 : m0)), sc1 = 0.125f * __builtin_amdgcn_exp2f(lg2 * (float)(dir == 0 ? 63 - m0 : m0 + 64));
    u32x4 kA[2], vA[2], kB[2], vB[2];
#define RS_ISSUE(KR, VR, c) do { _Pragma("unroll") for (int i_ = 0; i_ < 2; ++i_) { const unsigned o_ = (unsigned)((c) * 128 + 64 * i_) * DIN; KR[i_] = *(const u32x4*)(proj + gk + o_); VR[i_] = *(const u32x4*)(proj + gv + o_); } } while (0)
#define RS_COMMIT(KR, VR, buf) do { _Pragma("unroll") for (int i_ = 0; i_ < 2; ++i_) { const float sc_ = i_ == 0 ? sc0 : sc1; u32x4 w_; \
            _Pragma("unroll") for (int j_ = 0; j_ < 4; ++j_) { const unsigned u_ = KR[i_][j_]; w_[j_] = cvtpk(__uint_as_float(u_ << 16) * sc_, __uint_as_float(u_ & 0xffff0000u) * sc_); } \
            *(ATT_LAS u32x4*)(lds + (buf) * STG + KT + ldst + i_ * 8192) = w_; *(ATT_LAS u32x4*)(lds + (buf) * STG + VT + ldst + i_ * 8192) = VR[i_]; } } while (0)
#define RS_CHUNK(i) (dir == 0 ? (i) : 15 - (i))
    f32x16 acc;
#pragma unroll
    for (int i = 0; i < 16; ++i) acc[i] = 0.f;
    const int trb = ((lane & 15) >> 2) * 64 + ((lane >> 4) & 1) * 32 + (lane & 3) * 8 + hh * 1024;
#define RS_STEP(i, KR, VR) do { const int c_ = RS_CHUNK(i), buf_ = (i) & 1; \
        if (wid < 4) { bf16_t* dst_ = rst + ((((size_t)(b * 4 + h) * 16 + c_) * 2 + dir) * 128 + vhalf * 64 + vblk * 32 + r) * 64 + dblk * 32 + 4 * hh; \
            _Pragma("unroll") for (int g_ = 0; g_ < 4; ++g_) { uint2 w_; w_.x = cvtpk(acc[4 * g_], acc[4 * g_ + 1]); w_.y = cvtpk(acc[4 * g_ + 2], acc[4 * g_ + 3]); *(uint2*)(dst_ + 8 * g_) = w_; } \
            _Pragma("unroll") for (int k_ = 0; k_ < 16; ++k_) acc[k_] *= cd; \
            const ldsp kp_ = lds + buf_ * STG + KT + dblk * 512 + trb, vp_ = lds + buf_ * STG + VT + vblk * 512 + trb; \
            _Pragma("unroll") for (int ks_ = 0; ks_ < 8; ++ks_) { \
                const s16x4 alo_ = vtr(kp_ + ks_ * 2048), ahi_ = vtr(kp_ + ks_ * 2048 + 256), blo_ = vtr(vp_ + ks_ * 2048), bhi_ = vtr(vp_ + ks_ * 2048 + 256); \
                const bf16x8 a_ = {alo_[0], alo_[1], alo_[2], alo_[3], ahi_[0], ahi_[1], ahi_[2], ahi_[3]}, bb_ = {blo_[0], blo_[1], blo_[2], blo_[3], bhi_[0], bhi_[1], bhi_[2], bhi_[3]}; \
                acc = ATT_MFMA(a_, bb_, acc); } } \
        if ((i) + 1 < 16) RS_COMMIT(KR, VR, buf_ ^ 1); \
        if ((i) + 3 < 16) RS_ISSUE(KR, VR, RS_CHUNK((i) + 3)); \
        __syncthreads(); } while (0)
    __syncthreads();
    RS_ISSUE(kA, vA, RS_CHUNK(0)); RS_ISSUE(kB, vB, RS_CHUNK(1));
    RS_COMMIT(kA, vA, 0);
    RS_ISSUE(kA, vA, RS_CHUNK(2));
    __syncthreads();
    for (int i = 0; i < 16; i += 2) {
        RS_STEP(i, kB, vB);
        RS_STEP(i + 1, kA, vA);
    }
#undef RS_ISSUE
#undef RS_COMMIT
#undef RS_CHUNK
#undef RS_STEP
    asm volatile("s_waitcnt vmcnt(0)" ::: "memory");
    __syncthreads();
    if (tid == 0) { __builtin_amdgcn_fence(__ATOMIC_RELEASE, "agent"); asm volatile("s_waitcnt vmcnt(0)" ::: "memory"); __hip_atomic_fetch_add(cnt + (item >> 2), 1u, __ATOMIC_RELAXED, __HIP_MEMORY_SCOPE_AGENT); }
}
__device__ __forceinline__ void ret_wait_states(const unsigned* cnt, int bh0, int bh_stride, int n) {
    if (threadIdx.x == 0) {
        for (int i = 0; i < n; ++i) { unsigned sp = 0; while (__hip_atomic_load(cnt + bh0 + i * bh_stride, __ATOMIC_RELAXED, __HIP_MEMORY_SCOPE_AGENT) < 4u && ++sp < (1u << 20)) __builtin_amdgcn_s_sleep(2); }
        __builtin_amdgcn_fence(__ATOMIC_ACQUIRE, "agent"); asm volatile("s_waitcnt vmcnt(0)" ::: "memory");
    }
    __syncthreads();
}

__device__ __forceinline__ void ret_out_run(ldsp lds, int first, int stride, int nitems, const bf16_t* __restrict__ proj, const float* __restrict__ decay_logit, const bf16_t* __restrict__ rst, bf16_t* __restrict__ mixed) {
    int tid_ = threadIdx.x; asm volatile("" : "+v"(tid_));
    const int tid = tid_, lane = tid & 63, wid = __builtin_amdgcn_readfirstlane(tid >> 6), r = lane & 31, hh = lane >> 5;
    const int vhalf = wid & 1, nblk = wid >> 1;
    constexpr int KT = 0, VT = 16384, SLOT = 49152, RT = 2 * SLOT, SS = RT + 32768;
    unsigned ksrc[2], vsrc[4], rsrc[4];
#pragma unroll
    for (int i = 0; i < 2; ++i) { const int row = 16 * wid + 8 * i + (lane >> 3), ch = (lane & 7) ^ ((row >> 1) & 7); ksrc[i] = (unsigned)(row * DIN + C_BK + ch * 8); }
#pragma unroll
    for (int i = 0; i < 4; ++i) { const int row = 16 * wid + 8 * (i >> 1) + ((lane >> 2) & 7), ch = 4 * (2 * (i & 1) + (lane >> 5)) + (lane & 3); vsrc[i] = (unsigned)(row * DIN + C_BV + ch * 8); }
#pragma unroll
    for (int i = 0; i < 4; ++i) { const int pc = 4 * wid + i, row = 8 * (pc & 15) + (lane >> 3), ch = (lane & 7) ^ ((row >> 1) & 7); rsrc[i] = (unsigned)((pc >> 4) * 8192 + row * 64 + ch * 8); }
#define RO_DMA_KV(it, slot) do { const int c_ = (it) & 15, h_ = ((it) >> 4) & 3, b_ = (it) >> 6; const bf16_t* base_ = proj + ((size_t)b_ * SEQ + (size_t)c_ * 128) * DIN; \
        _Pragma("unroll") for (int i_ = 0; i_ < 2; ++i_) dma16(base_, 2u * (ksrc[i_] + (unsigned)h_ * 64u), (unsigned)(size_t)(lds + (slot) * SLOT + KT + wid * 2048 + i_ * 1024)); \
        _Pragma("unroll") for (int i_ = 0; i_ < 4; ++i_) dma16(base_, 2u * (vsrc[i_] + (unsigned)h_ * 128u), (unsigned)(size_t)(lds + (slot) * SLOT + VT + wid * 4096 + i_ * 1024)); } while (0)
#define RO_DMA_R(it) do { const bf16_t* base_ = rst + (size_t)((((it) >> 6) * 4 + (((it) >> 4) & 3)) * 16 + ((it) & 15)) * 2 * 8192; \
        _Pragma("unroll") for (int i_ = 0; i_ < 4; ++i_) dma16(base_, 2u * rsrc[i_], (unsigned)(size_t)(lds + RT + wid * 4096 + i_ * 1024)); } while (0)
#define RO_LOADQ(QF, it) do { const bf16_t* qp_ = proj + ((size_t)((it) >> 6) * SEQ + (size_t)((it) & 15) * 128 + nblk * 32 + r) * DIN + C_BQ + (((it) >> 4) & 3) * 64 + hh * 8; \
        _Pragma("unroll") for (int s_ = 0; s_ < 4; ++s_) QF[s_] = *(const bf16x8*)(qp_ + 16 * s_); } while (0)
    bf16x8 qn[4];
    __syncthreads();
    if (first < nitems) { RO_LOADQ(qn, first); RO_DMA_KV(first, 0); }
    asm volatile("s_waitcnt vmcnt(0)" ::: "memory");
    int slot = 0;
    for (int item = first; item < nitems; item += stride, slot ^= 1) {
        const int c = item & 15, h = (item >> 4) & 3, b = item >> 6;
        const float lgf = decay_logit[h], lgb = decay_logit[4 + h];
        const size_t tok0 = (size_t)b * SEQ + (size_t)c * 128;
        const int n = nblk * 32 + r;
        bf16x8 qf[4];
#pragma unroll
        for (int s = 0; s < 4; ++s) qf[s] = qn[s];
        asm volatile("s_waitcnt vmcnt(8) lgkmcnt(0)\n\ts_barrier" ::: "memory");
        RO_DMA_R(item);
        uint2 gvr[8];
        { const bf16_t* gp_ = proj + (tok0 + n) * DIN + C_BG + h * 128 + vhalf * 64 + 4 * hh;
#pragma unroll
          for (int j = 0; j < 8; ++j) gvr[j] = *(const uint2*)(gp_ + (j >> 2) * 32 + 8 * (j & 3)); }
        const bool has_next = item + stride < nitems;
        const ldsp kt = lds + slot * SLOT + KT, vt = lds + slot * SLOT + VT;
        f32x16 oi[2], of[2], ob[2];
#pragma unroll
        for (int v = 0; v < 2; ++v)
#pragma unroll
            for (int i = 0; i < 16; ++i) { oi[v][i] = 0.f; of[v][i] = 0.f; ob[v][i] = 0.f; }
        const int vbase = (4 * hh + ((lane & 15) >> 2)) * 64 + ((lane >> 4) & 1) * 32 + (lane & 3) * 8;
#pragma unroll
        for (int mb = 0; mb < 4; ++mb) {
            f32x16 p;
#pragma unroll
            for (int i = 0; i < 16; ++i) p[i] = 0.f;
            { const int m = mb * 32 + r; const int kb = m * 128, kx = (m >> 1) & 7;
#pragma unroll
              for (int s = 0; s < 4; ++s) { const bf16x8 ka = *(const ATT_LAS bf16x8*)(kt + kb + (((2 * s + hh) ^ kx) * 16)); p = ATT_MFMA(ka, qf[s], p); } }
#pragma unroll
            for (int i = 0; i < 16; ++i) {
                const int m = mb * 32 + crow(i, hh); const float dl = (float)(n - m);
                p[i] *= __builtin_amdgcn_exp2f(dl * (n >= m ? lgf : -lgb) - 3.f);
            }
#pragma unroll
            for (int s = 0; s < 2; ++s) {
                u32x4 wv;
#pragma unroll
                for (int j = 0; j < 4; ++j) wv[j] = cvtpk(p[8 * s + 2 * j], p[8 * s + 2 * j + 1]);
                const bf16x8 pb = __builtin_bit_cast(bf16x8, wv);
#pragma unroll
                for (int vb = 0; vb < 2; ++vb) {
                    const ldsp vp = vt + vbase + (vhalf * 2 + vb) * 512 + (4 * mb + 2 * s) * 2048;
                    const s16x4 lo = vtr(vp), hi = vtr(vp + 2048);
                    const bf16x8 va = {lo[0], lo[1], lo[2], lo[3], hi[0], hi[1], hi[2], hi[3]};
                    oi[vb] = ATT_MFMA(va, pb, oi[vb]);
                }
            }
        }
        asm volatile("s_waitcnt vmcnt(0) lgkmcnt(0)\n\ts_barrier" ::: "memory");
        if (has_next) RO_DMA_KV(item + stride, slot ^ 1);
#pragma unroll
        for (int vb = 0; vb < 2; ++vb) {
            const int v = vhalf * 64 + vb * 32 + r; const int rbase = RT + v * 128, rx = (v >> 1) & 7;
#pragma unroll
            for (int s = 0; s < 4; ++s) {
                const int co = ((2 * s + hh) ^ rx) * 16;
                const bf16x8 af = *(const ATT_LAS bf16x8*)(lds + rbase + co), ab = *(const ATT_LAS bf16x8*)(lds + rbase + 16384 + co);
                of[vb] = ATT_MFMA(af, qf[s], of[vb]); ob[vb] = ATT_MFMA(ab, qf[s], ob[vb]);
            }
        }
        const float qdf = __builtin_amdgcn_exp2f(lgf * (float)(n + 1)), qdb = __builtin_amdgcn_exp2f(lgb * (float)(128 - n));
        float ss = 0.f;
#pragma unroll
        for (int vb = 0; vb < 2; ++vb)
#pragma unroll
            for (int i = 0; i < 16; ++i) { const float v = oi[vb][i] + qdf * of[vb][i] + qdb * ob[vb][i]; oi[vb][i] = v; ss += v * v; }
        ss += __shfl_xor(ss, 32);
        ATT_LAS float* sx = (ATT_LAS float*)(lds + SS + (slot & 1) * 1024);
        if (hh == 0) sx[wid * 32 + r] = ss;
        asm volatile("s_waitcnt lgkmcnt(0)\n\ts_barrier" ::: "memory");
        const float tot = sx[wid * 32 + r] + sx[(wid ^ 1) * 32 + r];
        const float rs = rsqrtf(tot * (1.f / 128.f) + EPS);
        const size_t trow = tok0 + n;
        bf16_t* op = mixed + trow * DMIX + 512 + h * 128 + vhalf * 64 + 4 * hh;
        if (has_next) RO_LOADQ(qn, item + stride);
#pragma unroll
        for (int vb = 0; vb < 2; ++vb)
#pragma unroll
            for (int g = 0; g < 4; ++g) {
                const int dd = vb * 32 + 8 * g;
                const uint2 gv = gvr[vb * 4 + g];
                const float g0 = __uint_as_float(gv.x << 16), g1 = __uint_as_float(gv.x & 0xffff0000u), g2 = __uint_as_float(gv.y << 16), g3 = __uint_as_float(gv.y & 0xffff0000u);
                uint2 w; w.x = pk2(oi[vb][4 * g] * rs * g0, oi[vb][4 * g + 1] * rs * g1); w.y = pk2(oi[vb][4 * g + 2] * rs * g2, oi[vb][4 * g + 3] * rs * g3);
                *(uint2*)(op + dd) = w;
            }
    }
#undef RO_DMA_KV
#undef RO_DMA_R
#undef RO_LOADQ
}
}

namespace pool {
using att::ldsp; using att::bf16x8; using att::f32x16; using att::u32x4; using att::cvtpk; using att::crow;
typedef unsigned u32x2 __attribute__((ext_vector_type(2)));
constexpr size_t WS_PW = 28 * MiB;
__device__ __forceinline__ void pool_item(ldsp lds, int item, const bf16_t* __restrict__ proj, const bf16_t* __restrict__ pwT, const float* __restrict__ pool_scale, bf16_t* __restrict__ mixed) {
    int tid_ = threadIdx.x; asm volatile("" : "+v"(tid_));
    const int tid = tid_, lane = tid & 63, wid = __builtin_amdgcn_readfirstlane(tid >> 6), r = lane & 31, hh = lane >> 5;
    const int tokblk = wid >> 1, dhalf = wid & 1;
    const int t0 = item * 128, pos0 = t0 & (SEQ - 1);
    constexpr int RAW = 0, PL = 36864, GT = 69632, OT = 103424, RS = 264;
    u32x4 rreg[5];
#define PL_ISSUE(g) do { _Pragma("unroll") for (int i_ = 0; i_ < 5; ++i_) { const int e_ = tid + 512 * i_, row_ = e_ >> 4, pos_ = pos0 - 8 + row_; rreg[i_] = (u32x4){0u, 0u, 0u, 0u}; \
            if (e_ < 2304 && pos_ >= 0 && pos_ < SEQ) rreg[i_] = *(const u32x4*)(proj + (size_t)(t0 - 8 + row_) * DIN + C_CU + (g) * 128 + (e_ & 15) * 8); } } while (0)
#define PL_COMMIT() do { _Pragma("unroll") for (int i_ = 0; i_ < 5; ++i_) { const int e_ = tid + 512 * i_; if (e_ < 2304) *(ATT_LAS u32x4*)(lds + RAW + e_ * 16) = rreg[i_]; } } while (0)
    const int tok = tokblk * 32 + r;
    const size_t trow = (size_t)t0 + tok;
    __syncthreads();
    PL_ISSUE(0);
    PL_COMMIT();
    for (int g = 0; g < 4; ++g) {
        const int w2 = 1 << g;
        __syncthreads();
        bf16x8 af[2][8];
        { const bf16_t* wg = pwT + (size_t)g * 128 * 128 + (size_t)(dhalf * 64 + r) * 128 + hh * 8;
#pragma unroll
          for (int db = 0; db < 2; ++db)
#pragma unroll
              for (int ks = 0; ks < 8; ++ks) af[db][ks] = *(const bf16x8*)(wg + db * 32 * 128 + ks * 16); }
        const float* psc = pool_scale + g * 128 + dhalf * 64 + 4 * hh;
        float4 scv[2][4];
#pragma unroll
        for (int db = 0; db < 2; ++db)
#pragma unroll
            for (int q = 0; q < 4; ++q) scv[db][q] = *(const float4*)(psc + db * 32 + 8 * q);
        u32x4 greg[4];
#pragma unroll
        for (int i = 0; i < 4; ++i) { const int e = tid + 512 * i; greg[i] = *(const u32x4*)(proj + (size_t)(t0 + (e >> 4)) * DIN + C_CG + g * 128 + (e & 15) * 8); }
        if (g + 1 < 4) PL_ISSUE(g + 1);
        {
            const int cc = tid & 15, tb = (tid >> 4) * 4;
            const ATT_LAS u32x4* raw = (const ATT_LAS u32x4*)(lds + RAW) + cc;
            float s[8];
#pragma unroll
            for (int j = 0; j < 8; ++j) s[j] = 0.f;
#define PL_ACC(SGN, row) do { const u32x4 v_ = raw[(row) * 16]; _Pragma("unroll") for (int j_ = 0; j_ < 4; ++j_) { s[2 * j_] += SGN __uint_as_float(v_[j_] << 16); s[2 * j_ + 1] += SGN __uint_as_float(v_[j_] & 0xffff0000u); } } while (0)
            for (int p = tb - w2; p < tb + w2; ++p) PL_ACC(+, p + 8);
#pragma unroll
            for (int tt = 0; tt < 4; ++tt) {
                const int t = tb + tt, pos = pos0 + t;
                int lo = pos - w2; if (lo < 0) lo = 0; int hi = pos + w2; if (hi > SEQ) hi = SEQ;
                const float inv = 1.f / (float)(hi - lo);
                const u32x4 cur = raw[(t + 8) * 16]; u32x4 w;
#pragma unroll
                for (int j = 0; j < 4; ++j) w[j] = cvtpk(s[2 * j] * inv - __uint_as_float(cur[j] << 16), s[2 * j + 1] * inv - __uint_as_float(cur[j] & 0xffff0000u));
                *(ATT_LAS u32x4*)(lds + PL + t * 256 + ((cc ^ (t & 15)) * 16)) = w;
                if (tt < 3) { PL_ACC(+, t + w2 + 8); PL_ACC(-, t - w2 + 8); }
            }
#undef PL_ACC
        }
        __syncthreads();
        if (g + 1 < 4) PL_COMMIT();
#pragma unroll
        for (int i = 0; i < 4; ++i) { const int e = tid + 512 * i; const ldsp gd = lds + GT + (e >> 4) * RS + (e & 15) * 16; *(ATT_LAS u32x2*)gd = (u32x2){greg[i][0], greg[i][1]}; *(ATT_LAS u32x2*)(gd + 8) = (u32x2){greg[i][2], greg[i][3]}; }
        f32x16 acc[2];
#pragma unroll
        for (int db = 0; db < 2; ++db)
#pragma unroll
            for (int i = 0; i < 16; ++i) acc[db][i] = 0.f;
#pragma unroll
        for (int ks = 0; ks < 8; ++ks) {
            const bf16x8 bfrag = *(const ATT_LAS bf16x8*)(lds + PL + tok * 256 + (((2 * ks + hh) ^ (tok & 15)) * 16));
#pragma unroll
            for (int db = 0; db < 2; ++db) acc[db] = ATT_MFMA(af[db][ks], bfrag, acc[db]);
        }
        __syncthreads();
        {
            const ldsp gl = lds + GT + tok * RS + (dhalf * 64 + 4 * hh) * 2, ol = lds + OT + tok * RS + (dhalf * 64 + 4 * hh) * 2;
#pragma unroll
            for (int db = 0; db < 2; ++db)
#pragma unroll
                for (int q = 0; q < 4; ++q) {
                    const u32x2 gq = *(const ATT_LAS u32x2*)(gl + (db * 32 + 8 * q) * 2); const float4 sc = scv[db][q];
                    const float g0 = __uint_as_float(gq.x << 16), g1 = __uint_as_float(gq.x & 0xffff0000u), g2 = __uint_as_float(gq.y << 16), g3 = __uint_as_float(gq.y & 0xffff0000u);
                    u32x2 w; w.x = pk2(acc[db][4 * q] * sc.x * g0, acc[db][4 * q + 1] * sc.y * g1); w.y = pk2(acc[db][4 * q + 2] * sc.z * g2, acc[db][4 * q + 3] * sc.w * g3);
                    *(ATT_LAS u32x2*)(ol + (db * 32 + 8 * q) * 2) = w;
                }
        }
        __syncthreads();
#pragma unroll
        for (int i = 0; i < 4; ++i) { const int e = tid + 512 * i; const ldsp od = lds + OT + (e >> 4) * RS + (e & 15) * 16; const u32x2 a0 = *(const ATT_LAS u32x2*)od, a1 = *(const ATT_LAS u32x2*)(od + 8);
            *(u32x4*)(mixed + (size_t)(t0 + (e >> 4)) * DMIX + 1024 + g * 128 + (e & 15) * 8) = (u32x4){a0.x, a0.y, a1.x, a1.y}; }
    }
#undef PL_ISSUE
#undef PL_COMMIT
}
}

__global__ void __launch_bounds__(NT, 2) mega(Params P) {
    extern __shared__ __attribute__((aligned(16))) unsigned char lds_raw[];
    float* lds = (float*)lds_raw;
    PG8_LAS unsigned char* lds3 = (PG8_LAS unsigned char*)lds_raw;
    cg::grid_group grid = cg::this_grid();
    unsigned char* ws = P.ws;
    float* biastbl = (float*)(ws + WS_BIAS);
    bf16_t* proj = (bf16_t*)(ws + WS_PROJ); bf16_t* mixed = (bf16_t*)(ws + WS_MIX); bf16_t* xb = (bf16_t*)(ws + WS_XB);
    volatile LAS unsigned* bst = (volatile LAS unsigned*)(lds3 + (LDS_BYTES - 64));
    if (threadIdx.x == 0) { bst[0] = 0u; bst[1] = 0u; }
    __syncthreads();
    const XcdBarrier bar = xcd_barrier_post((unsigned*)ws, bst);
    ph_prologue(P, lds);
    if (P.use_cg_sync) grid.sync();
    xcd_barrier(bar);
    for (int l = 0; l < 2; ++l) {
        {
            pg8::Gemm g{xb, (const bf16_t*)(ws + WS_WIN) + (size_t)l * DIN * DM, T, DIN, DM};
            pg8::StaticOrder S; S.init(T, DIN, (int)gridDim.x, (int)blockIdx.x, WGM_P1);
            EpiProj E{proj, (const float*)(ws + (l == 0 ? WS_RSS0 : WS_RSS1)), (const float2*)(ws + WS_ROT), lds3 + 131072 + 8192};
            pg8::gemm_phase<EpiProj, pg8::StaticOrder, true, true>(lds3, g, S, E);
        }
        xcd_barrier(bar);
        {
            unsigned* cst = (unsigned*)(ws + WS_CNT) + l * 64;
            const att::ldsp ldsa = (att::ldsp)lds_raw;
            const int bid = (int)blockIdx.x, G = (int)gridDim.x;
            for (int it = bid; it < 256; it += G) ret::ret_state_item(ldsa, it, proj, (const float*)(ws + WS_CONST) + l * 8, (bf16_t*)(ws + ret::WS_RST), cst);
            const int rho = G == 256 ? ((bid & 7) * 2 + (bid >> 7)) % 5 : 4;
            att::attn_phase(ldsa, 0, rho, proj, biastbl, (const float*)(ws + WS_CONST) + 16 + l, l, P.subln + l * 128, mixed);
            __syncthreads();
            if (G == 256) ret::ret_wait_states(cst, bid >> 4 & 3 | (bid >> 6) << 2, 16, 4); else ret::ret_wait_states(cst, 0, 1, 64);
            ret::ret_out_run(ldsa, bid, G, 1024, proj, (const float*)(ws + WS_CONST) + l * 8, (const bf16_t*)(ws + ret::WS_RST), mixed);
            __syncthreads();
            for (int it = bid; it < 256; it += G) pool::pool_item(ldsa, it, proj, (const bf16_t*)(ws + pool::WS_PW) + (size_t)l * 4 * 128 * 128, P.pool_scale + l * 512, mixed);
            __syncthreads();
            att::attn_phase(ldsa, rho, 4, proj, biastbl, (const float*)(ws + WS_CONST) + 16 + l, l, P.subln + l * 128, mixed);
            __syncthreads();
        }
        xcd_barrier(bar);
        {
            pg8::Gemm g{mixed, (const bf16_t*)(ws + WS_WOUT) + (size_t)l * DM * DMIX, T, DM, DMIX};
            pg8::StaticOrder S; S.init(T, DM, (int)gridDim.x, (int)blockIdx.x);
            if (l == 0) { EpiOut<0> E{P.out, xb, (float*)(ws + WS_RSS1), lds3 + 131072 + 8192}; pg8::gemm_phase<EpiOut<0>, pg8::StaticOrder, true, true>(lds3, g, S, E); }
            else if (gridDim.x == 256) { EpiOutFinal E{P.out, xb, P.fnw, (float*)(ws + WS_SLOT), (unsigned*)(ws + WS_PCNT), lds3 + 131072, lds3 + 131072 + 8192}; pg8::gemm_phase<EpiOutFinal, pg8::StaticOrder, true, true>(lds3, g, S, E); }
            else { EpiOut<1> E{P.out, xb, (float*)(ws + WS_RSS1), lds3 + 131072 + 8192}; pg8::gemm_phase<EpiOut<1>, pg8::StaticOrder, true, true>(lds3, g, S, E); }
        }
        if (l == 0 || gridDim.x != 256) xcd_barrier(bar);
    }
    if (gridDim.x != 256) ph_final_norm(P.out, P.fnw);
}

extern "C" void kernel_launch(void* const* d_in, const int* in_sizes, int n_in, void* d_out, int out_size, void* d_ws, size_t ws_size, hipStream_t stream) {
    static int grid_blocks = 0;
    if (!grid_blocks) {
        int dev = 0, cus = 0, per_cu = 0;
        (void)hipGetDevice(&dev);
        (void)hipDeviceGetAttribute(&cus, hipDeviceAttributeMultiprocessorCount, dev);
        (void)hipFuncSetAttribute((const void*)mega, hipFuncAttributeMaxDynamicSharedMemorySize, LDS_BYTES);
        (void)hipOccupancyMaxActiveBlocksPerMultiprocessor(&per_cu, (const void*)mega, NT, LDS_BYTES);
        if (per_cu < 1) per_cu = 1;
        grid_blocks = 256;
        if (cus * per_cu < 256) fprintf(stderr, "kernel_launch: device capacity %d x %d < 256 workgroups: the cooperative launch will be rejected\n", cus, per_cu);
    }
    Params p{};
    p.x = (const float*)d_in[0]; p.norm_w = (const float*)d_in[1]; p.w_in = (const float*)d_in[2]; p.diff_lambda = (const float*)d_in[3];
    p.subln = (const float*)d_in[4]; p.decay = (const float*)d_in[5]; p.pool_w = (const float*)d_in[6]; p.pool_scale = (const float*)d_in[7];
    p.w_out = (const float*)d_in[8]; p.rel_bias = (const float*)d_in[9]; p.fnw = (const float*)d_in[10];
    p.out = (float*)d_out; p.ws = (unsigned char*)d_ws;
    (void)hipMemsetAsync(d_ws, 0, 65536, stream);
    void* args[] = {&p};
    hipError_t e = hipLaunchCooperativeKernel((const void*)mega, dim3(grid_blocks), dim3(NT), args, LDS_BYTES, stream);
    if (e != hipSuccess) fprintf(stderr, "cooperative launch failed: %s (grid %d)\n", hipGetErrorString(e), grid_blocks);
}
```

Measured before the change: 1.537 ms.

## Pipeline pool/retention stores, fold near-bias into MFMA init, group retention state items per XCD

Several independent changes land together. Pool weights are stored in a fragment-friendly layout and their loads are hoisted and prefetched across groups, with output stores deferred to overlap the next group. Retention-output gate loads and stores are coalesced through LDS, and the next KV DMA is issued earlier. Attention now seeds the near-diagonal bias directly into the MFMA accumulator instead of running a separate fix-up pass. Retention-state items are remapped so the four items of a head share an XCD, with one counter increment per group; this adds a runtime check of XCD placement and more fragile synchronisation logic.

```diff
diff --git a/kernel.hip b/kernel.hip
--- a/kernel.hip
+++ b/kernel.hip
@@ -22,6 +22,7 @@
 constexpr size_t MiB = 1u << 20;
 constexpr size_t WS_CONST = 768 * 1024;
 constexpr size_t WS_CNT = 49152;
+constexpr size_t WS_XMIS = WS_CNT + 1024;
 constexpr size_t WS_PCNT = 16384;
 constexpr size_t WS_SLOT = 1 * MiB + 131072;
 constexpr size_t WS_BIAS = 1 * MiB;
@@ -440,7 +441,7 @@
         for (int h = 0; h < 4; ++h) tbl[h * 4096 + i] = rel_bias[b * 4 + h] * 1.4426950408889634f;
     }
 }
-__device__ __forceinline__ void p0_transpose_item(const float* W, const float* sc, int K, int N, bf16_t* WT, LAS float* scr, int item, int lane, int nlim, float nscale, bool perm) {
+__device__ __forceinline__ void p0_transpose_item(const float* W, const float* sc, int K, int N, bf16_t* WT, LAS float* scr, int item, int lane, int nlim, float nscale, bool perm, bool frag = false) {
     const int nblk = N / 32, kb = item / nblk, nb = item % nblk, k0 = 64 * kb, n0 = 32 * nb; const float ns = n0 < nlim ? nscale : 1.f;
     int n0o = n0; if (perm) { const int tb = n0 & ~255, rel = n0 & 255; n0o = tb + ((rel >> 5) & 1) * 128 + (rel >> 6) * 32; }
     float v[32];
@@ -457,7 +458,8 @@
 #pragma unroll
     for (int j = 0; j < 4; ++j) { const int n = (lane >> 3) + 8 * j; const LAS float* s = scr + (8 * c) * 33 + n;
         uint4 o; o.x = pk2(s[0 * 33], s[1 * 33]); o.y = pk2(s[2 * 33], s[3 * 33]); o.z = pk2(s[4 * 33], s[5 * 33]); o.w = pk2(s[6 * 33], s[7 * 33]);
-        *(uint4*)(WT + (size_t)(n0o + n) * K + k0 + 8 * c) = o; }
+        if (frag) { const int d = n0 + n, kc = (k0 >> 3) + c; *(uint4*)(WT + (size_t)(((((d >> 5) * 8 + (kc >> 1)) * 2 + (kc & 1)) * 32 + (d & 31)) * 8)) = o; }
+        else *(uint4*)(WT + (size_t)(n0o + n) * K + k0 + 8 * c) = o; }
     asm volatile("s_waitcnt lgkmcnt(0)" ::: "memory");
 }
 __device__ __forceinline__ void ph_prologue(const Params& P, float* lds) {
@@ -485,7 +487,7 @@
     LAS float* scr = (LAS float*)lds + wave * (64 * 33);
     constexpr int I_IN = (DM / 64) * (DIN / 32), I_OUT = (DMIX / 64) * (DM / 32);
     constexpr int I_PW = (128 / 64) * (128 / 32);
-    for (int it = gw; it < 8 * I_PW; it += ngw) { const int mtx = it / I_PW; p0_transpose_item(P.pool_w + (size_t)mtx * 128 * 128, nullptr, 128, 128, (bf16_t*)(ws + (28u << 20)) + (size_t)mtx * 128 * 128, scr, it % I_PW, lane, 0, 1.f, false); }
+    for (int it = gw; it < 8 * I_PW; it += ngw) { const int mtx = it / I_PW; p0_transpose_item(P.pool_w + (size_t)mtx * 128 * 128, nullptr, 128, 128, (bf16_t*)(ws + (28u << 20)) + (size_t)mtx * 128 * 128, scr, it % I_PW, lane, 0, 1.f, false, true); }
     for (int it = gw; it < 2 * (I_IN + I_OUT); it += ngw) {
         int r = it;
         if (r < 2 * I_IN) { const int l = r / I_IN; r -= l * I_IN; p0_transpose_item(P.w_in + (size_t)l * DM * DIN, P.norm_w + l * DM, DM, DIN, (bf16_t*)(ws + WS_WIN) + (size_t)l * DIN * DM, scr, r, lane, 512, 0.125f * 1.4426950408889634f, true); }
@@ -594,12 +596,17 @@
 #define ATT_KPRE(tq) do { const ldsp kp_ = lds + ((tq) & 3) * 16384 + kbase; ka0_ = ATT_KRD(0, 0); kb0_ = ATT_KRD(0, 1); ka1_ = ATT_KRD(1, 0); kb1_ = ATT_KRD(1, 1); } while (0)
 #define ATT_QKEXP(PC0, PC1, PN0, PN1, tq, tv, KPRE) do { \
         const ldsp kp_ = lds + ((tq) & 3) * 16384 + kbase; const ldsp vp_ = lds + ((tv) & 3) * 16384 + vbase; \
-        { const float c_ = (ATT_SIDE(tq) == 2 ? bias_pos : bias_neg) - mref; if (__any(c_ != ccur_)) { ccur_ = c_; _Pragma("unroll") for (int i_ = 0; i_ < 16; ++i_) cin_[i_] = c_; } } \
+        const bool near_ = ATT_SIDE(tq) == 1;                      \
+        if (!near_) { const float c_ = (ATT_SIDE(tq) == 2 ? bias_pos : bias_neg) - mref; if (__any(c_ != ccur_)) { ccur_ = c_; _Pragma("unroll") for (int i_ = 0; i_ < 16; ++i_) cin_[i_] = c_; } } \
         if (!(KPRE)) { ka0_ = ATT_KRD(0, 0); kb0_ = ATT_KRD(0, 1); ka1_ = ATT_KRD(1, 0); kb1_ = ATT_KRD(1, 1); } \
         ATT_SB(); \
         ATT_EXP8(PC0, 0); \
         ATT_SB(); \
-        PN0 = ATT_MFMA(ka0_, qf[0], cin_); PN1 = ATT_MFMA(kb0_, qf[0], cin_); ka0_ = ATT_KRD(2, 0); kb0_ = ATT_KRD(2, 1); ATT_EXP8(PC0, 8); \
+        if (near_) { const int rb_ = (tq) * 64 - (q0 + r) + 256 + 4 * hh; \
+            _Pragma("unroll") for (int i_ = 0; i_ < 16; ++i_) { const int k_ = rb_ + (i_ & 3) + 8 * (i_ >> 2); PN0[i_] = tb[k_] - mref; PN1[i_] = tb[k_ + 32] - mref; } \
+            PN0 = ATT_MFMA(ka0_, qf[0], PN0); PN1 = ATT_MFMA(kb0_, qf[0], PN1); } \
+        else { PN0 = ATT_MFMA(ka0_, qf[0], cin_); PN1 = ATT_MFMA(kb0_, qf[0], cin_); } \
+        ka0_ = ATT_KRD(2, 0); kb0_ = ATT_KRD(2, 1); ATT_EXP8(PC0, 8); \
         ATT_SB(); \
         PN0 = ATT_MFMA(ka1_, qf[1], PN0); PN1 = ATT_MFMA(kb1_, qf[1], PN1); ka1_ = ATT_KRD(3, 0); kb1_ = ATT_KRD(3, 1); ATT_EXP8(PC1, 0); \
         ATT_SB(); \
@@ -626,12 +633,11 @@
 #define ATT_STEP_L(PC0, PC1, PN0, PN1, t) do { float mt_ = 0.f; \
         ATT_DMA(t); \
         ATT_QKEXP(PC0, PC1, PN0, PN1, (t) + 1, t, false); \
-        if ((t) + 1 < NTILE) ATT_NEARFIX(PN0, PN1, (t) + 1); \
         ATT_PVBLOCK(PC0, PC1, t, mt_ = rowmax32(PN0, PN1), (void)0); \
         if ((t) + 1 < NTILE) ATT_RESCALE(PN0, PN1); \
         ATT_CLOSE(t); } while (0)
 #define ATT_STEP_T(PP0, PP1, PC0, PC1, t) do { float mt_ = 0.f; \
-        if ((t) > 0) { ATT_NEARFIX(PC0, PC1, t); ATT_PVBLOCK(PP0, PP1, (t) - 1, mt_ = rowmax32(PC0, PC1), ATT_KPRE((t) + 1)); ATT_RESCALE(PC0, PC1); } else ATT_KPRE((t) + 1); \
+        if ((t) > 0) { ATT_PVBLOCK(PP0, PP1, (t) - 1, mt_ = rowmax32(PC0, PC1), ATT_KPRE((t) + 1)); ATT_RESCALE(PC0, PC1); } else ATT_KPRE((t) + 1); \
         ATT_DMA(t);                                                \
         ATT_QKEXP(PC0, PC1, PP0, PP1, (t) + 1, t, true);          \
         ATT_CLOSE(t); } while (0)
@@ -653,7 +659,7 @@
         const int vbase = VR + (4 * hh + ((lane & 15) >> 2)) * 64 + ((lane >> 4) & 1) * 32 + (lane & 3) * 8;
         asm volatile("s_waitcnt lgkmcnt(0)\n\ts_barrier" ::: "memory");
         ATT_ISSUE_K(pbat, 2); ATT_ISSUE_K(pbat, 3);
-        ATT_WAIT_BAR(10);
+        if (mp == 0 && it > i_lo) ATT_WAIT_BAR(12); else ATT_WAIT_BAR(10);
         const float bias_neg = tb[0], bias_pos = tb[511];
         f32x16 o[4];
 #pragma unroll
@@ -775,9 +781,10 @@
 
 namespace ret {
 using att::ldsp; using att::bf16x8; using att::s16x4; using att::f32x16; using att::u32x4; using att::vtr; using att::cvtpk; using att::crow;
+typedef unsigned u32x2 __attribute__((ext_vector_type(2)));
 constexpr size_t WS_RST = 480 * MiB;
 
-__device__ __forceinline__ void ret_state_item(ldsp lds, int item, const bf16_t* __restrict__ proj, const float* __restrict__ decay_logit, bf16_t* __restrict__ rst, unsigned* cnt) {
+__device__ __forceinline__ void ret_state_item(ldsp lds, int item, const bf16_t* __restrict__ proj, const float* __restrict__ decay_logit, bf16_t* __restrict__ rst, unsigned* cnt, unsigned* pre) {
     int tid_ = threadIdx.x; asm volatile("" : "+v"(tid_));
     const int tid = tid_, lane = tid & 63, wid = __builtin_amdgcn_readfirstlane(tid >> 6), r = lane & 31, hh = lane >> 5;
     const int vhalf = item & 1, dir = (item >> 1) & 1, h = (item >> 2) & 3, b = item >> 4;
@@ -801,8 +808,11 @@
     for (int i = 0; i < 16; ++i) acc[i] = 0.f;
     const int trb = ((lane & 15) >> 2) * 64 + ((lane >> 4) & 1) * 32 + (lane & 3) * 8 + hh * 1024;
 #define RS_STEP(i, KR, VR) do { const int c_ = RS_CHUNK(i), buf_ = (i) & 1; \
-        if (wid < 4) { bf16_t* dst_ = rst + ((((size_t)(b * 4 + h) * 16 + c_) * 2 + dir) * 128 + vhalf * 64 + vblk * 32 + r) * 64 + dblk * 32 + 4 * hh; \
-            _Pragma("unroll") for (int g_ = 0; g_ < 4; ++g_) { uint2 w_; w_.x = cvtpk(acc[4 * g_], acc[4 * g_ + 1]); w_.y = cvtpk(acc[4 * g_ + 2], acc[4 * g_ + 3]); *(uint2*)(dst_ + 8 * g_) = w_; } \
+        if (wid < 4) { unsigned char* dst_ = (unsigned char*)(rst + ((((size_t)(b * 4 + h) * 16 + c_) * 2 + dir) * 128 + vhalf * 64 + vblk * 32 + r) * 64 + dblk * 32) + hh * 16; \
+            _Pragma("unroll") for (int j_ = 0; j_ < 2; ++j_) {     \
+                unsigned a0_ = cvtpk(acc[8 * j_], acc[8 * j_ + 1]), a1_ = cvtpk(acc[8 * j_ + 2], acc[8 * j_ + 3]), b0_ = cvtpk(acc[8 * j_ + 4], acc[8 * j_ + 5]), b1_ = cvtpk(acc[8 * j_ + 6], acc[8 * j_ + 7]); \
+                { const auto r0_ = __builtin_amdgcn_permlane32_swap(a0_, b0_, false, false); a0_ = r0_[0]; b0_ = r0_[1]; const auto r1_ = __builtin_amdgcn_permlane32_swap(a1_, b1_, false, false); a1_ = r1_[0]; b1_ = r1_[1]; } \
+                *(u32x4*)(dst_ + 32 * j_) = (u32x4){a0_, a1_, b0_, b1_}; } \
             _Pragma("unroll") for (int k_ = 0; k_ < 16; ++k_) acc[k_] *= cd; \
             const ldsp kp_ = lds + buf_ * STG + KT + dblk * 512 + trb, vp_ = lds + buf_ * STG + VT + vblk * 512 + trb; \
             _Pragma("unroll") for (int ks_ = 0; ks_ < 8; ++ks_) { \
@@ -827,7 +837,13 @@
 #undef RS_STEP
     asm volatile("s_waitcnt vmcnt(0)" ::: "memory");
     __syncthreads();
-    if (tid == 0) { __builtin_amdgcn_fence(__ATOMIC_RELEASE, "agent"); asm volatile("s_waitcnt vmcnt(0)" ::: "memory"); __hip_atomic_fetch_add(cnt + (item >> 2), 1u, __ATOMIC_RELAXED, __HIP_MEMORY_SCOPE_AGENT); }
+    if (tid == 0) {
+        if (pre) {
+            if (__hip_atomic_fetch_add(pre + (item >> 2), 1u, __ATOMIC_RELAXED, __HIP_MEMORY_SCOPE_AGENT) == 3u) {
+                __builtin_amdgcn_fence(__ATOMIC_RELEASE, "agent"); asm volatile("s_waitcnt vmcnt(0)" ::: "memory");
+                __hip_atomic_fetch_add(cnt + (item >> 2), 4u, __ATOMIC_RELAXED, __HIP_MEMORY_SCOPE_AGENT); }
+        } else { __builtin_amdgcn_fence(__ATOMIC_RELEASE, "agent"); asm volatile("s_waitcnt vmcnt(0)" ::: "memory"); __hip_atomic_fetch_add(cnt + (item >> 2), 1u, __ATOMIC_RELAXED, __HIP_MEMORY_SCOPE_AGENT); }
+    }
 }
 __device__ __forceinline__ void ret_wait_states(const unsigned* cnt, int bh0, int bh_stride, int n) {
     if (threadIdx.x == 0) {
@@ -869,12 +885,12 @@
         bf16x8 qf[4];
 #pragma unroll
         for (int s = 0; s < 4; ++s) qf[s] = qn[s];
-        asm volatile("s_waitcnt vmcnt(8) lgkmcnt(0)\n\ts_barrier" ::: "memory");
+        asm volatile("s_waitcnt vmcnt(4) lgkmcnt(0)\n\ts_barrier" ::: "memory");
         RO_DMA_R(item);
-        uint2 gvr[8];
-        { const bf16_t* gp_ = proj + (tok0 + n) * DIN + C_BG + h * 128 + vhalf * 64 + 4 * hh;
-#pragma unroll
-          for (int j = 0; j < 8; ++j) gvr[j] = *(const uint2*)(gp_ + (j >> 2) * 32 + 8 * (j & 3)); }
+        u32x4 gq[4];
+        { const bf16_t* gp_ = proj + (tok0 + nblk * 32) * DIN + C_BG + h * 128 + vhalf * 64;
+#pragma unroll
+          for (int j = 0; j < 4; ++j) { const int e = lane + 64 * j; gq[j] = *(const u32x4*)(gp_ + (size_t)(e >> 3) * DIN + (e & 7) * 8); } }
         const bool has_next = item + stride < nitems;
         const ldsp kt = lds + slot * SLOT + KT, vt = lds + slot * SLOT + VT;
         f32x16 oi[2], of[2], ob[2];
@@ -910,9 +926,12 @@
                     oi[vb] = ATT_MFMA(va, pb, oi[vb]);
                 }
             }
-        }
-        asm volatile("s_waitcnt vmcnt(0) lgkmcnt(0)\n\ts_barrier" ::: "memory");
-        if (has_next) RO_DMA_KV(item + stride, slot ^ 1);
+            if (mb == 0 && has_next) RO_DMA_KV(item + stride, slot ^ 1);
+        }
+        if (has_next) asm volatile("s_waitcnt vmcnt(6) lgkmcnt(0)\n\ts_barrier" ::: "memory"); else asm volatile("s_waitcnt vmcnt(0) lgkmcnt(0)\n\ts_barrier" ::: "memory");
+        const ldsp stg = lds + slot * SLOT + wid * 4352;
+#pragma unroll
+        for (int j = 0; j < 4; ++j) { const int e = lane + 64 * j; const ldsp gd = stg + (e >> 3) * 136 + (e & 7) * 16; *(ATT_LAS u32x2*)gd = (u32x2){gq[j][0], gq[j][1]}; *(ATT_LAS u32x2*)(gd + 8) = (u32x2){gq[j][2], gq[j][3]}; }
 #pragma unroll
         for (int vb = 0; vb < 2; ++vb) {
             const int v = vhalf * 64 + vb * 32 + r; const int rbase = RT + v * 128, rx = (v >> 1) & 7;
@@ -936,18 +955,23 @@
         const float tot = sx[wid * 32 + r] + sx[(wid ^ 1) * 32 + r];
         const float rs = rsqrtf(tot * (1.f / 128.f) + EPS);
         const size_t trow = tok0 + n;
-        bf16_t* op = mixed + trow * DMIX + 512 + h * 128 + vhalf * 64 + 4 * hh;
         if (has_next) RO_LOADQ(qn, item + stride);
-#pragma unroll
-        for (int vb = 0; vb < 2; ++vb)
-#pragma unroll
-            for (int g = 0; g < 4; ++g) {
-                const int dd = vb * 32 + 8 * g;
-                const uint2 gv = gvr[vb * 4 + g];
-                const float g0 = __uint_as_float(gv.x << 16), g1 = __uint_as_float(gv.x & 0xffff0000u), g2 = __uint_as_float(gv.y << 16), g3 = __uint_as_float(gv.y & 0xffff0000u);
-                uint2 w; w.x = pk2(oi[vb][4 * g] * rs * g0, oi[vb][4 * g + 1] * rs * g1); w.y = pk2(oi[vb][4 * g + 2] * rs * g2, oi[vb][4 * g + 3] * rs * g3);
-                *(uint2*)(op + dd) = w;
-            }
+        { const ldsp tr_ = stg + r * 136 + 8 * hh;
+#pragma unroll
+          for (int vb = 0; vb < 2; ++vb)
+#pragma unroll
+              for (int g = 0; g < 4; ++g) {
+                  const int dd = vb * 32 + 8 * g;
+                  const u32x2 gv = *(const ATT_LAS u32x2*)(tr_ + dd * 2);
+                  const float g0 = __uint_as_float(gv.x << 16), g1 = __uint_as_float(gv.x & 0xffff0000u), g2 = __uint_as_float(gv.y << 16), g3 = __uint_as_float(gv.y & 0xffff0000u);
+                  u32x2 w; w.x = pk2(oi[vb][4 * g] * rs * g0, oi[vb][4 * g + 1] * rs * g1); w.y = pk2(oi[vb][4 * g + 2] * rs * g2, oi[vb][4 * g + 3] * rs * g3);
+                  *(ATT_LAS u32x2*)(tr_ + dd * 2) = w;
+              }
+          asm volatile("s_waitcnt lgkmcnt(0)" ::: "memory");
+          bf16_t* ob_ = mixed + (tok0 + nblk * 32) * DMIX + 512 + h * 128 + vhalf * 64;
+#pragma unroll
+          for (int j = 0; j < 4; ++j) { const int e = lane + 64 * j; const ldsp od = stg + (e >> 3) * 136 + (e & 7) * 16; const u32x2 a0 = *(const ATT_LAS u32x2*)od, a1 = *(const ATT_LAS u32x2*)(od + 8);
+              *(u32x4*)(ob_ + (size_t)(e >> 3) * DMIX + (e & 7) * 8) = (u32x4){a0.x, a0.y, a1.x, a1.y}; } }
     }
 #undef RO_DMA_KV
 #undef RO_DMA_R
@@ -969,29 +993,25 @@
 #define PL_ISSUE(g) do { _Pragma("unroll") for (int i_ = 0; i_ < 5; ++i_) { const int e_ = tid + 512 * i_, row_ = e_ >> 4, pos_ = pos0 - 8 + row_; rreg[i_] = (u32x4){0u, 0u, 0u, 0u}; \
             if (e_ < 2304 && pos_ >= 0 && pos_ < SEQ) rreg[i_] = *(const u32x4*)(proj + (size_t)(t0 - 8 + row_) * DIN + C_CU + (g) * 128 + (e_ & 15) * 8); } } while (0)
 #define PL_COMMIT() do { _Pragma("unroll") for (int i_ = 0; i_ < 5; ++i_) { const int e_ = tid + 512 * i_; if (e_ < 2304) *(ATT_LAS u32x4*)(lds + RAW + e_ * 16) = rreg[i_]; } } while (0)
+#define PL_STORE(gq) do { _Pragma("unroll") for (int i_ = 0; i_ < 4; ++i_) { const int e_ = tid + 512 * i_; const ldsp od_ = lds + OT + (e_ >> 4) * RS + (e_ & 15) * 16; \
+            const u32x2 a0_ = *(const ATT_LAS u32x2*)od_, a1_ = *(const ATT_LAS u32x2*)(od_ + 8); \
+            *(u32x4*)(mixed + (size_t)(t0 + (e_ >> 4)) * DMIX + 1024 + (gq) * 128 + (e_ & 15) * 8) = (u32x4){a0_.x, a0_.y, a1_.x, a1_.y}; } } while (0)
     const int tok = tokblk * 32 + r;
     const size_t trow = (size_t)t0 + tok;
     __syncthreads();
+    bf16x8 af[2][8]; float4 scv[2][4]; u32x4 greg[4];
+#define PL_LOAD_AF(g) do { const bf16_t* wg_ = pwT + (size_t)(g) * 128 * 128 + (size_t)(dhalf * 2) * 4096 + lane * 8; \
+        _Pragma("unroll") for (int db_ = 0; db_ < 2; ++db_) _Pragma("unroll") for (int ks_ = 0; ks_ < 8; ++ks_) af[db_][ks_] = *(const bf16x8*)(wg_ + db_ * 4096 + ks_ * 512); } while (0)
+#define PL_LOAD_SC(g) do { const float* psc_ = pool_scale + (g) * 128 + dhalf * 64 + 4 * hh; \
+        _Pragma("unroll") for (int db_ = 0; db_ < 2; ++db_) _Pragma("unroll") for (int q_ = 0; q_ < 4; ++q_) scv[db_][q_] = *(const float4*)(psc_ + db_ * 32 + 8 * q_); } while (0)
+#define PL_LOAD_G(g) do { _Pragma("unroll") for (int i_ = 0; i_ < 4; ++i_) { const int e_ = tid + 512 * i_; greg[i_] = *(const u32x4*)(proj + (size_t)(t0 + (e_ >> 4)) * DIN + C_CG + (g) * 128 + (e_ & 15) * 8); } } while (0)
     PL_ISSUE(0);
     PL_COMMIT();
+    PL_LOAD_AF(0);
     for (int g = 0; g < 4; ++g) {
         const int w2 = 1 << g;
         __syncthreads();
-        bf16x8 af[2][8];
-        { const bf16_t* wg = pwT + (size_t)g * 128 * 128 + (size_t)(dhalf * 64 + r) * 128 + hh * 8;
-#pragma unroll
-          for (int db = 0; db < 2; ++db)
-#pragma unroll
-              for (int ks = 0; ks < 8; ++ks) af[db][ks] = *(const bf16x8*)(wg + db * 32 * 128 + ks * 16); }
-        const float* psc = pool_scale + g * 128 + dhalf * 64 + 4 * hh;
-        float4 scv[2][4];
-#pragma unroll
-        for (int db = 0; db < 2; ++db)
-#pragma unroll
-            for (int q = 0; q < 4; ++q) scv[db][q] = *(const float4*)(psc + db * 32 + 8 * q);
-        u32x4 greg[4];
-#pragma unroll
-        for (int i = 0; i < 4; ++i) { const int e = tid + 512 * i; greg[i] = *(const u32x4*)(proj + (size_t)(t0 + (e >> 4)) * DIN + C_CG + g * 128 + (e & 15) * 8); }
+        PL_LOAD_SC(g); PL_LOAD_G(g);
         if (g + 1 < 4) PL_ISSUE(g + 1);
         {
             const int cc = tid & 15, tb = (tid >> 4) * 4;
@@ -1015,6 +1035,7 @@
 #undef PL_ACC
         }
         __syncthreads();
+        if (g > 0) PL_STORE(g - 1);
         if (g + 1 < 4) PL_COMMIT();
 #pragma unroll
         for (int i = 0; i < 4; ++i) { const int e = tid + 512 * i; const ldsp gd = lds + GT + (e >> 4) * RS + (e & 15) * 16; *(ATT_LAS u32x2*)gd = (u32x2){greg[i][0], greg[i][1]}; *(ATT_LAS u32x2*)(gd + 8) = (u32x2){greg[i][2], greg[i][3]}; }
@@ -1029,7 +1050,8 @@
 #pragma unroll
             for (int db = 0; db < 2; ++db) acc[db] = ATT_MFMA(af[db][ks], bfrag, acc[db]);
         }
-        __syncthreads();
+        asm volatile("s_waitcnt lgkmcnt(0)\n\ts_barrier" ::: "memory");
+        if (g + 1 < 4) PL_LOAD_AF(g + 1);
         {
             const ldsp gl = lds + GT + tok * RS + (dhalf * 64 + 4 * hh) * 2, ol = lds + OT + tok * RS + (dhalf * 64 + 4 * hh) * 2;
 #pragma unroll
@@ -1042,12 +1064,14 @@
                     *(ATT_LAS u32x2*)(ol + (db * 32 + 8 * q) * 2) = w;
                 }
         }
-        __syncthreads();
-#pragma unroll
-        for (int i = 0; i < 4; ++i) { const int e = tid + 512 * i; const ldsp od = lds + OT + (e >> 4) * RS + (e & 15) * 16; const u32x2 a0 = *(const ATT_LAS u32x2*)od, a1 = *(const ATT_LAS u32x2*)(od + 8);
-            *(u32x4*)(mixed + (size_t)(t0 + (e >> 4)) * DMIX + 1024 + g * 128 + (e & 15) * 8) = (u32x4){a0.x, a0.y, a1.x, a1.y}; }
-    }
+    }
+    __syncthreads();
+    PL_STORE(3);
 #undef PL_ISSUE
+#undef PL_LOAD_AF
+#undef PL_LOAD_SC
+#undef PL_LOAD_G
+#undef PL_STORE
 #undef PL_COMMIT
 }
 }
@@ -1064,9 +1088,12 @@
     if (threadIdx.x == 0) { bst[0] = 0u; bst[1] = 0u; }
     __syncthreads();
     const XcdBarrier bar = xcd_barrier_post((unsigned*)ws, bst);
+    if (threadIdx.x == 0 && blockIdx.x < 8u) __hip_atomic_store((unsigned*)(ws + WS_XMIS) + blockIdx.x, bar.x + 1u, __ATOMIC_RELAXED, __HIP_MEMORY_SCOPE_AGENT);
     ph_prologue(P, lds);
     if (P.use_cg_sync) grid.sync();
     xcd_barrier(bar);
+    if (threadIdx.x == 0 && __hip_atomic_load((const unsigned*)(ws + WS_XMIS) + (blockIdx.x & 7u), __ATOMIC_RELAXED, __HIP_MEMORY_SCOPE_AGENT) != bar.x + 1u)
+        __hip_atomic_fetch_add((unsigned*)(ws + WS_XMIS) + 8, 1u, __ATOMIC_RELAXED, __HIP_MEMORY_SCOPE_AGENT);
     for (int l = 0; l < 2; ++l) {
         {
             pg8::Gemm g{xb, (const bf16_t*)(ws + WS_WIN) + (size_t)l * DIN * DM, T, DIN, DM};
@@ -1079,7 +1106,9 @@
             unsigned* cst = (unsigned*)(ws + WS_CNT) + l * 64;
             const att::ldsp ldsa = (att::ldsp)lds_raw;
             const int bid = (int)blockIdx.x, G = (int)gridDim.x;
-            for (int it = bid; it < 256; it += G) ret::ret_state_item(ldsa, it, proj, (const float*)(ws + WS_CONST) + l * 8, (bf16_t*)(ws + ret::WS_RST), cst);
+            const bool grouped = G == 256 && __builtin_amdgcn_readfirstlane((int)__hip_atomic_load((const unsigned*)(ws + WS_XMIS) + 8, __ATOMIC_RELAXED, __HIP_MEMORY_SCOPE_AGENT)) == 0;
+            for (int it = (grouped ? ((((bid & 7) * 8 + (bid >> 5)) << 2) | ((bid >> 3) & 3)) : bid); it < 256; it += G)
+                ret::ret_state_item(ldsa, it, proj, (const float*)(ws + WS_CONST) + l * 8, (bf16_t*)(ws + ret::WS_RST), cst, grouped ? cst + 128 : (unsigned*)nullptr);
             const int rho = G == 256 ? ((bid & 7) * 2 + (bid >> 7)) % 5 : 4;
             att::attn_phase(ldsa, 0, rho, proj, biastbl, (const float*)(ws + WS_CONST) + 16 + l, l, P.subln + l * 128, mixed);
             __syncthreads();
```

New measurement: 1.467 ms, median of 2. 1.05x faster.
